# Performance work log

Measured on AMD Instinct MI355X. Metric: run time of the kernel, lower is better.

The kernel has to match this reference:

```python
"""Hybrid bidirectional encoder block (1 layer) with parallel gated token mixers and a PEER channel mixer.

Per layer l:
  h    = RMSNorm(x)
  proj = h @ W_in            single combined projection, columns partitioned into
                             [HGRN2 q | HGRN2 i | HGRN2 f_fwd | HGRN2 f_bwd | HGRN2 out-gate |
                              conv B | conv C | conv h | memory-attn q | 3 merge gates]
  A: bidirectional HGRN2 (4 heads, state 128x128, chunkwise), group RMSNorm, swish output gate
  B: short gated conv  y = B * conv3(C * h), centred depthwise width-3
  M: 4-head cross-attention into 256 memory tokens (mem)
  each branch projected to D_MODEL, merged with per-channel sigmoid gates, one output projection
  x    = x + W_out(sum_n sigmoid(g_n) * W_n(branch_n))
  x    = x + PEER(RMSNorm(x))   8 heads, product keys 128x128 -> 16384 single-neuron experts
  y    = RMSNorm_final(x)
Inputs: x (BATCH, SEQ, D_MODEL), mem (BATCH, 256, D_MODEL), per-layer weights.
Output: (BATCH, SEQ, D_MODEL).
"""
import jax, jax.numpy as jnp
from jax import lax

D_MODEL = 1024
BATCH = 16
SEQ = 2048
DEPTH = 1

EPS = 1e-6
N_MEM = 256
BRANCH_WIDTH = 512
N_BRANCH = 3
HG_HEADS = 4
HG_DK = 128
HG_DV = 128
HG_WIDTH = HG_HEADS * HG_DV
HG_CHUNK = 64
SC_WIDTH = BRANCH_WIDTH
SC_KERNEL = 3
MX_HEADS = 4
MX_HD = 128
MX_WIDTH = MX_HEADS * MX_HD
IN_SPLITS = tuple(BRANCH_WIDTH * i for i in range(1, 10))
IN_COLS = 9 * BRANCH_WIDTH + N_BRANCH * D_MODEL
PEER_HEADS = 8
PEER_NKEYS = 128
PEER_N = PEER_NKEYS * PEER_NKEYS
PEER_DQ = 256
PEER_TOPK = 16
PEER_TOKEN_BLOCK = 128


def rms_norm(x, g):
    xf = x.astype(jnp.float32)
    y = xf * lax.rsqrt(jnp.mean(xf * xf, axis=-1, keepdims=True) + EPS)
    return (y * g.astype(jnp.float32)).astype(x.dtype)


def hgrn2_chunk_scan(q, k, v, log_f):
    """Forward-direction HGRN2 recurrence in chunkwise form (float32).
    S_t = diag(f_t) S_{t-1} + k_t v_t^T,  o_t = S_t^T q_t.
    q, k, log_f: (B, S, H, DK); v: (B, S, H, DV) -> (B, S, H, DV)."""
    B, S, H, _ = q.shape
    C = HG_CHUNK
    n = S // C
    to_chunks = lambda t: t.reshape(B, n, C, H, t.shape[-1]).transpose(0, 3, 1, 2, 4)
    q, k, v, log_f = map(to_chunks, (q, k, v, log_f))
    G = jnp.cumsum(log_f, axis=3)
    G_ref = G[:, :, :, C // 2 - 1:C // 2, :]
    q_r = q * jnp.exp(G - G_ref)
    k_r = k * jnp.exp(G_ref - G)
    scores = jnp.einsum('bhncd,bhnsd->bhncs', q_r, k_r)
    mask = jnp.tril(jnp.ones((C, C), dtype=bool))
    intra = jnp.einsum('bhncs,bhnse->bhnce', jnp.where(mask, scores, 0.0), v)
    G_last = G[:, :, :, -1:, :]
    dS = jnp.einsum('bhncd,bhnce->bhnde', k * jnp.exp(G_last - G), v)
    decay = jnp.exp(G_last[:, :, :, 0, :])

    def step(S_prev, inp):
        dS_c, dec_c = inp
        return dec_c[..., None] * S_prev + dS_c, S_prev

    S0 = jnp.zeros((B, H, q.shape[-1], v.shape[-1]), jnp.float32)
    _, S_start = lax.scan(step, S0, (jnp.moveaxis(dS, 2, 0), jnp.moveaxis(decay, 2, 0)))
    S_start = jnp.moveaxis(S_start, 0, 2)
    inter = jnp.einsum('bhncd,bhnde->bhnce', q * jnp.exp(G), S_start)
    o = intra + inter
    return o.transpose(0, 2, 3, 1, 4).reshape(B, S, H, v.shape[-1])


def hgrn2_direction(q, v, z, lb, reverse):
    """One scan direction with its own forget-gate logits z and lower bound lb."""
    B, S = z.shape[:2]
    zf = z.astype(jnp.float32)
    log_f = jnp.log(lb + (1.0 - lb) * jax.nn.sigmoid(zf))
    k = (1.0 - lb) * jax.nn.sigmoid(-zf)
    heads = lambda t: t.reshape(B, S, HG_HEADS, HG_DK)
    args = (heads(q), heads(k), v.reshape(B, S, HG_HEADS, HG_DV), heads(log_f))
    if reverse:
        args = tuple(jnp.flip(t, axis=1) for t in args)
    o = hgrn2_chunk_scan(*args)
    return jnp.flip(o, axis=1) if reverse else o


def token_mixers(h, mem, w_in, lb, hg_norm_g, sc_conv_w, mem_norm_g, w_mem_kv, w_branch, w_out):
    B, S, _ = h.shape
    proj = h @ w_in
    hq, hi, hf_fwd, hf_bwd, hg, sb, sc, sh, mq, gates = jnp.split(proj, IN_SPLITS, axis=-1)

    q = jax.nn.silu(hq.astype(jnp.float32))
    v = hi.astype(jnp.float32)
    o = hgrn2_direction(q, v, hf_fwd, lb[0], False) + hgrn2_direction(q, v, hf_bwd, lb[1], True)
    o = o * lax.rsqrt(jnp.mean(o * o, axis=-1, keepdims=True) + EPS)
    y_hg = (o.reshape(B, S, HG_WIDTH) * hg_norm_g.astype(jnp.float32)
            * jax.nn.silu(hg.astype(jnp.float32))).astype(h.dtype)

    u = sc * sh
    conv = lax.conv_general_dilated(u, sc_conv_w[:, None, :], window_strides=(1,), padding='SAME',
                                    dimension_numbers=('NWC', 'WIO', 'NWC'),
                                    feature_group_count=SC_WIDTH)
    y_sc = sb * conv

    m = rms_norm(mem, mem_norm_g)
    mk, mv = jnp.split(m @ w_mem_kv, 2, axis=-1)
    qh = mq.reshape(B, S, MX_HEADS, MX_HD)
    kh = mk.reshape(B, N_MEM, MX_HEADS, MX_HD)
    vh = mv.reshape(B, N_MEM, MX_HEADS, MX_HD)
    logits = jnp.einsum('bshd,bmhd->bhsm', qh, kh).astype(jnp.float32) * (MX_HD ** -0.5)
    p = jax.nn.softmax(logits, axis=-1).astype(h.dtype)
    y_mx = jnp.einsum('bhsm,bmhd->bshd', p, vh).reshape(B, S, MX_WIDTH)

    branches = jnp.stack([y_hg, y_sc, y_mx], axis=2)
    projected = jnp.einsum('bsnc,ncd->bsnd', branches, w_branch)
    gate = jax.nn.sigmoid(gates.reshape(B, S, N_BRANCH, D_MODEL))
    merged = jnp.sum(gate * projected, axis=2)
    return merged @ w_out


def peer(h, w_q, sub_keys, u, v):
    """Product-key retrieval over PEER_N single-neuron experts."""
    B, S, D = h.shape
    T = B * S
    hf = h.reshape(T, D)
    q = (hf @ w_q).reshape(T, PEER_HEADS, 2, PEER_DQ // 2).astype(jnp.float32)
    s = jnp.einsum('thpd,hpkd->thpk', q, sub_keys.astype(jnp.float32))
    top_s, top_i = lax.top_k(s, PEER_TOPK)
    cand_s = (top_s[:, :, 0, :, None] + top_s[:, :, 1, None, :]).reshape(T, PEER_HEADS, -1)
    cand_i = (top_i[:, :, 0, :, None] * PEER_NKEYS + top_i[:, :, 1, None, :]).reshape(T, PEER_HEADS, -1)
    best_s, best_pos = lax.top_k(cand_s, PEER_TOPK)
    expert_idx = jnp.take_along_axis(cand_i, best_pos, axis=-1)
    gate = jax.nn.softmax(best_s, axis=-1).astype(h.dtype)

    nb = T // PEER_TOKEN_BLOCK

    def block(args):
        xb, idxb, gb = args
        ub = jnp.take(u, idxb, axis=0)
        act = jax.nn.gelu(jnp.einsum('td,thkd->thk', xb, ub), approximate=False)
        vb = jnp.take(v, idxb, axis=0)
        return jnp.einsum('thk,thkd->td', gb * act, vb)

    out = lax.map(block, (hf.reshape(nb, PEER_TOKEN_BLOCK, D),
                          expert_idx.reshape(nb, PEER_TOKEN_BLOCK, PEER_HEADS, PEER_TOPK),
                          gate.reshape(nb, PEER_TOKEN_BLOCK, PEER_HEADS, PEER_TOPK)))
    return out.reshape(B, S, D)


def setup_inputs(seed: int = 0) -> dict:
    key = jax.random.key(seed)
    ks = jax.random.split(key, 20)
    f32 = jnp.float32
    nrm = lambda k, shape, scale: jax.random.normal(k, shape, f32) * scale
    gain = lambda k, shape: 1.0 + 0.05 * jax.random.normal(k, shape, f32)
    return {
        "x": nrm(ks[0], (BATCH, SEQ, D_MODEL), 1.0),
        "mem": nrm(ks[1], (BATCH, N_MEM, D_MODEL), 1.0),
        "norm_mix_g": gain(ks[2], (DEPTH, D_MODEL)),
        "w_in": nrm(ks[3], (DEPTH, D_MODEL, IN_COLS), D_MODEL ** -0.5),
        "hg_lb": nrm(ks[4], (DEPTH + 1, 2, HG_WIDTH), 0.1),
        "hg_norm_g": gain(ks[5], (DEPTH, HG_WIDTH)),
        "sc_conv_w": nrm(ks[6], (DEPTH, SC_KERNEL, SC_WIDTH), SC_KERNEL ** -0.5),
        "mem_norm_g": gain(ks[7], (DEPTH, D_MODEL)),
        "w_mem_kv": nrm(ks[8], (DEPTH, D_MODEL, 2 * MX_WIDTH), D_MODEL ** -0.5),
        "w_branch": nrm(ks[9], (DEPTH, N_BRANCH, BRANCH_WIDTH, D_MODEL), BRANCH_WIDTH ** -0.5),
        "w_out": nrm(ks[10], (DEPTH, D_MODEL, D_MODEL), D_MODEL ** -0.5),
        "norm_ffn_g": gain(ks[11], (DEPTH, D_MODEL)),
        "peer_w_q": nrm(ks[12], (DEPTH, D_MODEL, PEER_HEADS * PEER_DQ), D_MODEL ** -0.5),
        "peer_sub_keys": nrm(ks[13], (DEPTH, PEER_HEADS, 2, PEER_NKEYS, PEER_DQ // 2), (PEER_DQ // 2) ** -0.5),
        "peer_u": nrm(ks[14], (DEPTH, PEER_N, D_MODEL), D_MODEL ** -0.5),
        "peer_v": nrm(ks[15], (DEPTH, PEER_N, D_MODEL), D_MODEL ** -0.5),
        "final_norm_g": gain(ks[16], (D_MODEL,)),
    }


def reference(x, mem, norm_mix_g, w_in, hg_lb, hg_norm_g, sc_conv_w, mem_norm_g, w_mem_kv,
              w_branch, w_out, norm_ffn_g, peer_w_q, peer_sub_keys, peer_u, peer_v, final_norm_g):
    lb_table = jnp.cumsum(jax.nn.softmax(hg_lb.astype(jnp.float32), axis=0), axis=0)
    for l in range(DEPTH):
        h = rms_norm(x, norm_mix_g[l])
        x = x + token_mixers(h, mem, w_in[l], lb_table[l], hg_norm_g[l], sc_conv_w[l],
                             mem_norm_g[l], w_mem_kv[l], w_branch[l], w_out[l])
        h = rms_norm(x, norm_ffn_g[l])
        x = x + peer(h, peer_w_q[l], peer_sub_keys[l], peer_u[l], peer_v[l])
    return rms_norm(x, final_norm_g)
```

## Files before the change

kernel.hip:

```cpp
#include <hip/hip_runtime.h>
#include <cstdio>
#include <cstdint>

#ifndef MK_N_LAUNCHES
#define MK_N_LAUNCHES 1
#endif

#define LAS __attribute__((address_space(3)))
#define GAS __attribute__((address_space(1)))
typedef unsigned short bf16;
typedef short bf16x8 __attribute__((ext_vector_type(8)));
typedef short s16x4 __attribute__((ext_vector_type(4)));
typedef short v4i16_t __attribute__((ext_vector_type(4)));
typedef float f32x2 __attribute__((ext_vector_type(2)));
typedef float f32x4 __attribute__((ext_vector_type(4)));
typedef float f32x16 __attribute__((ext_vector_type(16)));
typedef unsigned u32x2 __attribute__((ext_vector_type(2)));
typedef unsigned u32x4 __attribute__((ext_vector_type(4)));
typedef __bf16 bf16x2_t __attribute__((ext_vector_type(2)));
typedef GAS unsigned gu32;
#define RLX_AGENT __ATOMIC_RELAXED, __HIP_MEMORY_SCOPE_AGENT
#define DI __device__ __forceinline__

constexpr int D_MODEL = 1024, BATCH = 16, SEQ = 2048, T_ALL = BATCH * SEQ;
constexpr int NGRP = 2, BG = BATCH / NGRP, TG = BG * SEQ;
constexpr int PC = 7680;
constexpr int C_HQ = 0, C_HI = 512, C_FF = 1024, C_FB = 1536, C_HG = 2048, C_SB = 2560, C_SC = 3072, C_SH = 3584, C_MQ = 4096, C_GATE = 4608;
constexpr int NMEM = 256, CHUNK = 64, NCHUNK = SEQ / CHUNK;
constexpr float EPS = 1e-6f;

constexpr size_t MiB = 1u << 20;
constexpr size_t WS_CTL = 0, CTL_ZERO_BYTES = 1 * MiB;
constexpr size_t WS_LB = 1 * MiB;
constexpr size_t WS_SSP = 2 * MiB;
constexpr size_t WS_DEC = 4 * MiB;
constexpr size_t WS_WIN = 5 * MiB, WS_WKV = 20 * MiB, WS_WBR = 22 * MiB, WS_WOUT = 25 * MiB, WS_WQ = 27 * MiB, WS_KBD = 31 * MiB;
constexpr size_t WS_MN = 32 * MiB, WS_KMEM = 40 * MiB, WS_VT = 44 * MiB;
constexpr size_t WS_XG = 48 * MiB;
constexpr size_t WS_YHG = 112 * MiB, WS_YSC = 128 * MiB, WS_YMX = 144 * MiB;
constexpr size_t WS_DS = 160 * MiB;
constexpr size_t WS_MACC = 160 * MiB;
constexpr size_t WS_MERGED = 224 * MiB;
constexpr size_t WS_PROJ = 256 * MiB;
constexpr size_t WS_U = 496 * MiB, WS_V = 504 * MiB;
constexpr size_t WS_Q = 176 * MiB;
constexpr size_t WS_S = 256 * MiB;
constexpr size_t WS_PL = 448 * MiB;
constexpr size_t WS_END = 512 * MiB;
constexpr size_t OUT_SST = 64 * MiB;

constexpr int LDS_BYTES = 160 * 1024;
constexpr int MISC_OFF = LDS_BYTES - 512;
constexpr int NWAVES = 8;

DI unsigned f2bf(float f) { unsigned u = __builtin_bit_cast(unsigned, f); return (u + 0x7fffu + ((u >> 16) & 1u)) >> 16; }
DI unsigned pk2(float lo, float hi) { return f2bf(lo) | (f2bf(hi) << 16); }
DI float bf2f(unsigned short b) { return __builtin_bit_cast(float, (unsigned)b << 16); }
DI float bflo(unsigned w) { return __builtin_bit_cast(float, w << 16); }
DI float bfhi(unsigned w) { return __builtin_bit_cast(float, w & 0xffff0000u); }
DI float wave_sum(float v) {
#pragma unroll
    for (int o = 1; o < 64; o <<= 1) v += __shfl_xor(v, o);
    return v;
}
DI unsigned cvtpk(float lo, float hi) { f32x2 v = {lo, hi}; bf16x2_t b = __builtin_convertvector(v, bf16x2_t); return __builtin_bit_cast(unsigned, b); }
template <int CTRL> DI unsigned dpp_u(unsigned v) { return (unsigned)__builtin_amdgcn_update_dpp(0, (int)v, CTRL, 0xF, 0xF, false); }
template <int CTRL> DI float dpp_f(float v) { return __builtin_bit_cast(float, __builtin_amdgcn_update_dpp(0, __builtin_bit_cast(int, v), CTRL, 0xF, 0xF, false)); }
DI float bperm_f(int addr, float v) { return __builtin_bit_cast(float, __builtin_amdgcn_ds_bpermute(addr, __builtin_bit_cast(int, v))); }
DI unsigned row_max16(unsigned m) { m = max(m, dpp_u<0xB1>(m)); m = max(m, dpp_u<0x4E>(m)); m = max(m, dpp_u<0x141>(m)); return max(m, dpp_u<0x140>(m)); }
DI float row_sum16(float v) { v += dpp_f<0xB1>(v); v += dpp_f<0x4E>(v); v += dpp_f<0x141>(v); return v + dpp_f<0x140>(v); }

DI float fast_sig(float z) { return __builtin_amdgcn_rcpf(1.0f + __builtin_amdgcn_exp2f(-1.4426950408889634f * z)); }
DI float sigmoidf_(float z) { return 1.0f / (1.0f + __expf(-z)); }

namespace pg8 {
constexpr int BM = 256, BK = 64, HALF = 128, HTB = HALF * BK * 2, STAGE_BYTES = 8 * HTB, NXCD = 8, WGM = 8;
__host__ __device__ __forceinline__ int lds_byte(int r, int c) { const int st = (r >> 4) * 2 + (c >> 5), rr = r & 15, cc = c & 31, ob = rr * 64 + cc * 2; return st * 1024 + (ob ^ (((ob >> 9) & 1) << 5)); }
__host__ __device__ __forceinline__ void stage_rc(int b, int& R, int& C) { const int st = b / 1024, sb = b % 1024, swz = sb ^ (((sb >> 9) & 1) << 5); R = (st >> 1) * 16 + swz / 64; C = (st & 1) * 32 + (swz % 64) / 2; }
__host__ __device__ __forceinline__ int perm32(int rho) { const int n = rho >> 4, i = rho & 15; return 8 * (i >> 2) + 4 * n + (i & 3); }

struct Unit { int pm, pn, z; };
struct Gemm { int lda, ldb, K; };

struct StaticOrder {
    int nM, nN, nwg, G, c;
    __device__ void init(int M, int N, int G_, int c_) { nM = M / BM; nN = N / BM; nwg = nM * nN; G = G_; c = c_; }
    __device__ bool tile(int i, Unit& u) const {
        const long L = (long)i * G + c; if (L >= nwg) return false;
        int wgid = (int)L; { const int q = nwg / NXCD, r = nwg % NXCD, xcd = wgid % NXCD, off = wgid / NXCD; wgid = (xcd < r ? xcd * (q + 1) : r * (q + 1) + (xcd - r) * q) + off; }
        const int nig = WGM * nN, gid = wgid / nig, fm = gid * WGM, gsz = (nM - fm) < WGM ? (nM - fm) : WGM;
        u.pm = fm + ((wgid % nig) % gsz); u.pn = (wgid % nig) / gsz; u.z = 0; return true;
    }
};

DI unsigned cvt_pk_bf16(float lo, float hi) { return cvtpk(lo, hi); }

template <class Epi, class Sched, bool ALIGN_EPI, bool SP2>
DI void gemm_phase(LAS unsigned char* lds, const Gemm g, const Sched& S, const Epi& E) {
    int tid_ = threadIdx.x; asm volatile("" : "+v"(tid_));
    const int tid = tid_, wid = __builtin_amdgcn_readfirstlane(tid >> 6), lane = tid & 63, wr = wid >> 2, wc = wid & 3, fr = lane & 15, fq = lane >> 4;
    int K_ = g.K; asm volatile("" : "+s"(K_));
    const int K = K_, nt = K / BK;
    unsigned voffA[2], voffB[2];
#pragma unroll
    for (int i = 0; i < 2; ++i) { int R, C; stage_rc(tid * 16 + i * 8192, R, C); const int Rb = Epi::PERM ? ((R & ~31) + perm32(R & 31)) : R;
        voffA[i] = (unsigned)(R * g.lda + C) * 2u; voffB[i] = (unsigned)(Rb * g.ldb + C) * 2u; }
    const size_t kstep = (size_t)(BK * 2);
    const size_t hA = (size_t)HALF * g.lda * 2, hB = (size_t)HALF * g.ldb * 2;
    const unsigned ldsw = (unsigned)wid * 1024u;
    const int aoff = lds_byte(wr * 64 + fr, fq * 8), boff = lds_byte(wc * 32 + fr, fq * 8);
#define PG8_SA(b, h) (((b) * 2 + (h)) * HTB)
#define PG8_SB(b, h) ((4 + (b) * 2 + (h)) * HTB)
#define PG8_STAGE(bufoff, gbase, voff) do { _Pragma("unroll") for (int _i = 0; _i < 2; ++_i) \
        __builtin_amdgcn_global_load_lds((const unsigned*)((const char*)(gbase) + (voff)[_i]), (LAS unsigned*)(lds + (bufoff) + ldsw + _i * 8192), 16, 0, 0); } while (0)
#define PG8_LDA(dst, b, h) do { _Pragma("unroll") for (int m = 0; m < 4; ++m) _Pragma("unroll") for (int k = 0; k < 2; ++k) dst[m][k] = *(const LAS bf16x8*)(lds + PG8_SA(b, h) + aoff + m * 2048 + k * 1024); } while (0)
#define PG8_LDB(dst, b, h) do { _Pragma("unroll") for (int n = 0; n < 2; ++n) _Pragma("unroll") for (int k = 0; k < 2; ++k) dst[n][k] = *(const LAS bf16x8*)(lds + PG8_SB(b, h) + boff + n * 2048 + k * 1024); } while (0)
#define PG8_MMA(ai, bj, At, Bt) do { __builtin_amdgcn_s_setprio(1); _Pragma("unroll") for (int m = 0; m < 4; ++m) _Pragma("unroll") for (int n = 0; n < 2; ++n) _Pragma("unroll") for (int k = 0; k < 2; ++k) \
        acc[ai][bj][m][n] = __builtin_amdgcn_mfma_f32_16x16x32_bf16(Bt[n][k], At[m][k], acc[ai][bj][m][n], 0, 0, 0); __builtin_amdgcn_s_setprio(0); } while (0)
#define PG8_WAIT_V(n) asm volatile("s_waitcnt vmcnt(" #n ")" ::: "memory")
#define PG8_WAIT_L(n) asm volatile("s_waitcnt lgkmcnt(" #n ")" ::: "memory")
#define PG8_BAR __builtin_amdgcn_s_barrier()
#define PG8_SCHED __builtin_amdgcn_sched_barrier(0)
    Unit cur, nxt; int ui = 0;
    if (!S.next(0, cur)) return;
    f32x4 acc[2][2][4][2];
#pragma unroll
    for (int a = 0; a < 2; ++a)
#pragma unroll
        for (int b = 0; b < 2; ++b)
#pragma unroll
            for (int m = 0; m < 4; ++m)
#pragma unroll
                for (int n = 0; n < 2; ++n) acc[a][b][m][n] = (f32x4){0.f, 0.f, 0.f, 0.f};
    bf16x8 At[4][2], B0[2][2], B1[2][2];
    const char* cA = S.a_base(cur); const char* cB = S.b_base(cur);
    if constexpr (SP2) {
        PG8_STAGE(PG8_SB(0, 0), cB, voffB); PG8_STAGE(PG8_SB(0, 1), cB + hB, voffB); PG8_STAGE(PG8_SA(0, 0), cA, voffA); PG8_STAGE(PG8_SA(0, 1), cA + hA, voffA);
        if (wr == 1) PG8_BAR;
        PG8_WAIT_V(2); PG8_BAR;
        PG8_STAGE(PG8_SB(1, 0), cB + kstep, voffB); PG8_STAGE(PG8_SA(1, 0), cA + kstep, voffA); PG8_STAGE(PG8_SB(1, 1), cB + hB + kstep, voffB);
        PG8_WAIT_V(6); PG8_BAR;
    } else {
        PG8_STAGE(PG8_SB(0, 0), cB, voffB); PG8_STAGE(PG8_SA(0, 0), cA, voffA); PG8_STAGE(PG8_SB(0, 1), cB + hB, voffB); PG8_STAGE(PG8_SA(0, 1), cA + hA, voffA);
        if (wr == 1) PG8_BAR;
        PG8_WAIT_V(4); PG8_BAR;
        PG8_STAGE(PG8_SB(1, 0), cB + kstep, voffB); PG8_STAGE(PG8_SA(1, 0), cA + kstep, voffA); PG8_STAGE(PG8_SB(1, 1), cB + hB + kstep, voffB);
        PG8_WAIT_V(6); PG8_BAR;
    }
    for (;;) {
        const bool has_next = S.next(ui + 1, nxt);
        const char* nA = has_next ? S.a_base(nxt) : cA; const char* nB = has_next ? S.b_base(nxt) : cB;
        for (int t = 0; t < nt; t += 2) {
            const bool last = (t == nt - 2);
            const char* a1 = cA + (size_t)(t + 1) * kstep;
            const char* a2 = last ? nA : cA + (size_t)(t + 2) * kstep; const char* b2 = last ? nB : cB + (size_t)(t + 2) * kstep;
            const char* a3 = a2 + kstep; const char* b3 = b2 + kstep;
            if constexpr (SP2) {
            PG8_LDB(B0, 0, 0); PG8_LDB(B1, 0, 1); PG8_SCHED; PG8_LDA(At, 0, 0); PG8_STAGE(PG8_SA(1, 1), a1 + hA, voffA);
            PG8_WAIT_V(8); PG8_WAIT_L(0); PG8_BAR; PG8_MMA(0, 0, At, B0); PG8_MMA(0, 1, At, B1); PG8_BAR; PG8_SCHED;
            PG8_LDA(At, 0, 1); PG8_STAGE(PG8_SB(0, 0), b2, voffB); PG8_STAGE(PG8_SB(0, 1), b2 + hB, voffB); PG8_STAGE(PG8_SA(0, 0), a2, voffA);
            PG8_WAIT_V(8); PG8_WAIT_L(0); PG8_BAR; PG8_MMA(1, 0, At, B0); PG8_MMA(1, 1, At, B1); PG8_BAR; PG8_SCHED;
            PG8_LDB(B0, 1, 0); PG8_LDB(B1, 1, 1); PG8_SCHED; PG8_LDA(At, 1, 0); PG8_STAGE(PG8_SA(0, 1), a2 + hA, voffA);
            PG8_WAIT_V(8); PG8_WAIT_L(0); PG8_BAR; PG8_MMA(0, 0, At, B0); PG8_MMA(0, 1, At, B1); PG8_BAR; PG8_SCHED;
            PG8_LDA(At, 1, 1); PG8_STAGE(PG8_SB(1, 0), b3, voffB); PG8_STAGE(PG8_SB(1, 1), b3 + hB, voffB); PG8_STAGE(PG8_SA(1, 0), a3, voffA);
            PG8_WAIT_V(8); PG8_WAIT_L(0); PG8_BAR; PG8_MMA(1, 0, At, B0); PG8_MMA(1, 1, At, B1); PG8_BAR; PG8_SCHED;
            } else {
            PG8_LDB(B0, 0, 0); PG8_SCHED; PG8_LDA(At, 0, 0); PG8_STAGE(PG8_SA(1, 1), a1 + hA, voffA);
            PG8_WAIT_L(8); PG8_BAR; PG8_WAIT_L(0); PG8_MMA(0, 0, At, B0); PG8_BAR; PG8_SCHED;
            PG8_LDB(B1, 0, 1); PG8_STAGE(PG8_SB(0, 0), b2, voffB);
            PG8_BAR; PG8_WAIT_L(0); PG8_MMA(0, 1, At, B1); PG8_BAR;
            PG8_LDA(At, 0, 1); PG8_STAGE(PG8_SA(0, 0), a2, voffA);
            PG8_BAR; PG8_WAIT_L(0); PG8_MMA(1, 0, At, B0); PG8_BAR; PG8_SCHED;
            PG8_STAGE(PG8_SB(0, 1), b2 + hB, voffB);
            PG8_WAIT_V(6); PG8_BAR; PG8_MMA(1, 1, At, B1); PG8_BAR;
            PG8_LDB(B0, 1, 0); PG8_SCHED; PG8_LDA(At, 1, 0); PG8_STAGE(PG8_SA(0, 1), a2 + hA, voffA);
            PG8_WAIT_L(8); PG8_BAR; PG8_WAIT_L(0); PG8_MMA(0, 0, At, B0); PG8_BAR; PG8_SCHED;
            PG8_LDB(B1, 1, 1); PG8_STAGE(PG8_SB(1, 0), b3, voffB);
            PG8_BAR; PG8_WAIT_L(0); PG8_MMA(0, 1, At, B1); PG8_BAR;
            PG8_LDA(At, 1, 1); PG8_STAGE(PG8_SA(1, 0), a3, voffA);
            PG8_BAR; PG8_WAIT_L(0); PG8_MMA(1, 0, At, B0); PG8_BAR; PG8_SCHED;
            PG8_STAGE(PG8_SB(1, 1), b3 + hB, voffB);
            PG8_WAIT_V(6); PG8_BAR; PG8_MMA(1, 1, At, B1); PG8_BAR;
            }
        }
        if constexpr (ALIGN_EPI) { if (wr == 0) PG8_BAR; }
        E(acc, cur, wr, wc, fr, fq);
        if (!has_next) break;
#pragma unroll
        for (int a = 0; a < 2; ++a)
#pragma unroll
            for (int b = 0; b < 2; ++b)
#pragma unroll
                for (int m = 0; m < 4; ++m)
#pragma unroll
                    for (int n = 0; n < 2; ++n) acc[a][b][m][n] = (f32x4){0.f, 0.f, 0.f, 0.f};
        cur = nxt; cA = nA; cB = nB; ++ui;
        if constexpr (ALIGN_EPI) { if (wr == 1) PG8_BAR; }
    }
    PG8_WAIT_V(0);
    if constexpr (!ALIGN_EPI) { if (wr == 0) PG8_BAR; }
    PG8_BAR;
#undef PG8_SA
#undef PG8_SB
#undef PG8_STAGE
#undef PG8_LDA
#undef PG8_LDB
#undef PG8_MMA
#undef PG8_WAIT_V
#undef PG8_WAIT_L
#undef PG8_BAR
#undef PG8_SCHED
}
}

namespace pg8 {
struct PlainOrder : StaticOrder {
    const char* A; const char* Bt; size_t a_tile, b_tile;
    __device__ bool next(int i, Unit& u) const { return tile(i, u); }
    DI const char* a_base(const Unit& u) const { return A + (size_t)u.pm * a_tile; }
    DI const char* b_base(const Unit& u) const { return Bt + (size_t)u.pn * b_tile; }
};
struct InOrder : StaticOrder {
    const char* H; const char* Win; const char* Mn; const char* Wkv; int n_extra;
    __device__ bool next(int i, Unit& u) const {
        const long L = (long)i * G + c;
        if (L >= (long)nwg + n_extra) return false;
        Unit t; t.pm = 0; t.pn = 0; t.z = 0;
        const bool main_tile = L < nwg;
        if (main_tile) (void)tile(i, t);
        const int e = (int)(L - nwg);
        const int pm1 = e >> 1, pn1 = e & 1, pm2 = (e - 32) >> 4, pn2 = (e - 32) & 15; const bool k1 = e < 32;
        u.pm = main_tile ? t.pm : (k1 ? pm1 : pm2); u.pn = main_tile ? t.pn : (k1 ? pn1 : pn2); u.z = main_tile ? 0 : (k1 ? 1 : 2);
        return true;
    }
    DI const char* a_base(const Unit& u) const { const long d1 = Mn - H, d2 = (Wkv + (size_t)512 * 1024 * 2) - H; return H + ((u.z == 1) ? d1 : 0L) + ((u.z == 2) ? d2 : 0L) + (size_t)u.pm * (256 * 1024 * 2); }
    DI const char* b_base(const Unit& u) const { const long d1 = Wkv - Win, d2 = Mn - Win; return Win + ((u.z == 1) ? d1 : 0L) + ((u.z == 2) ? d2 : 0L) + (size_t)u.pn * (256 * 1024 * 2); }
};
struct EpiIn {
    static constexpr bool PERM = true;
    bf16* proj; bf16* kmem; bf16* vt;
    DI void operator()(const f32x4 (&acc)[2][2][4][2], const Unit& u, int wr, int wc, int fr, int fq) const {
        const long dk = kmem - proj, dv = vt - proj; bf16* O = proj + ((u.z == 1) ? dk : 0L) + ((u.z == 2) ? dv : 0L); const int ldc = PC + ((u.z == 1) ? 512 - PC : 0) + ((u.z == 2) ? BATCH * NMEM - PC : 0);
        const int row0 = u.pm * BM + wr * 64 + fr, col0 = u.pn * BM + wc * 32 + 8 * fq;
#pragma unroll
        for (int ai = 0; ai < 2; ++ai)
#pragma unroll
            for (int m = 0; m < 4; ++m) { bf16* rowp = O + (size_t)(row0 + ai * HALF + m * 16) * ldc + col0;
#pragma unroll
                for (int bj = 0; bj < 2; ++bj) { const f32x4 v0 = acc[ai][bj][m][0], v1 = acc[ai][bj][m][1];
                    u32x4 w; w.x = cvt_pk_bf16(v0[0], v0[1]); w.y = cvt_pk_bf16(v0[2], v0[3]); w.z = cvt_pk_bf16(v1[0], v1[1]); w.w = cvt_pk_bf16(v1[2], v1[3]);
                    *(u32x4*)(rowp + bj * HALF) = w; } }
    }
};
struct BranchOrder : StaticOrder {
    const char* Y; const char* Wb;
    __device__ bool next(int i, Unit& u) const { if (!tile(i / 3, u)) return false; u.z = i % 3; return true; }
    DI const char* a_base(const Unit& u) const { return Y + (size_t)u.z * (16 * MiB) + (size_t)u.pm * (256 * 512 * 2); }
    DI const char* b_base(const Unit& u) const { return Wb + (size_t)u.z * (1024 * 512 * 2) + (size_t)u.pn * (256 * 512 * 2); }
};
struct ScoreOrder : StaticOrder {
    const char* Q; const char* Kbd;
    __device__ bool next(int i, Unit& u) const { return tile(i, u); }
    DI const char* a_base(const Unit& u) const { return Q + (size_t)u.pm * (256 * 2048 * 2) + (size_t)u.pn * 512; }
    DI const char* b_base(const Unit& u) const { return Kbd + (size_t)u.pn * (256 * 256 * 2); }
};

struct EpiBf16 {
    static constexpr bool PERM = true;
    bf16* O; int ldc;
    DI void operator()(const f32x4 (&acc)[2][2][4][2], const Unit& u, int wr, int wc, int fr, int fq) const {
        const int row0 = u.pm * BM + wr * 64 + fr, col0 = u.pn * BM + wc * 32 + 8 * fq;
#pragma unroll
        for (int ai = 0; ai < 2; ++ai)
#pragma unroll
            for (int m = 0; m < 4; ++m) { bf16* rowp = O + (size_t)(row0 + ai * HALF + m * 16) * ldc + col0;
#pragma unroll
                for (int bj = 0; bj < 2; ++bj) { const f32x4 v0 = acc[ai][bj][m][0], v1 = acc[ai][bj][m][1];
                    u32x4 w; w.x = cvt_pk_bf16(v0[0], v0[1]); w.y = cvt_pk_bf16(v0[2], v0[3]); w.z = cvt_pk_bf16(v1[0], v1[1]); w.w = cvt_pk_bf16(v1[2], v1[3]);
                    *(u32x4*)(rowp + bj * HALF) = w; } }
    }
};
struct EpiQ {
    static constexpr bool PERM = true;
    bf16* O; int ldc; const float* ssp;
    DI void operator()(const f32x4 (&acc)[2][2][4][2], const Unit& u, int wr, int wc, int fr, int fq) const {
        const int row0 = u.pm * BM + wr * 64 + fr, col0 = u.pn * BM + wc * 32 + 8 * fq;
#pragma unroll
        for (int ai = 0; ai < 2; ++ai)
#pragma unroll
            for (int m = 0; m < 4; ++m) { const int row = row0 + ai * HALF + m * 16; const f32x4* sp = (const f32x4*)(ssp + (size_t)row * 16);
                const f32x4 s0 = sp[0], s1 = sp[1], s2 = sp[2], s3 = sp[3];
                const float ss = ((s0[0] + s0[1]) + (s0[2] + s0[3])) + ((s1[0] + s1[1]) + (s1[2] + s1[3])) + ((s2[0] + s2[1]) + (s2[2] + s2[3])) + ((s3[0] + s3[1]) + (s3[2] + s3[3]));
                const float rs = 1.0f / sqrtf(ss * (1.0f / 1024.0f) + EPS);
                bf16* rowp = O + (size_t)row * ldc + col0;
#pragma unroll
                for (int bj = 0; bj < 2; ++bj) { const f32x4 v0 = acc[ai][bj][m][0] * rs, v1 = acc[ai][bj][m][1] * rs;
                    u32x4 w; w.x = cvt_pk_bf16(v0[0], v0[1]); w.y = cvt_pk_bf16(v0[2], v0[3]); w.z = cvt_pk_bf16(v1[0], v1[1]); w.w = cvt_pk_bf16(v1[2], v1[3]);
                    *(u32x4*)(rowp + bj * HALF) = w; }
                asm volatile("" ::: "memory"); }
    }
};
struct EpiF32 {
    static constexpr bool PERM = false;
    float* C; int ldc;
    DI void operator()(const f32x4 (&acc)[2][2][4][2], const Unit& u, int wr, int wc, int fr, int fq) const {
        const int row0 = u.pm * BM + wr * 64 + fr, col0 = u.pn * BM + wc * 32 + 4 * fq;
#pragma unroll
        for (int ai = 0; ai < 2; ++ai)
#pragma unroll
            for (int m = 0; m < 4; ++m) { float* rowp = C + (size_t)(row0 + ai * HALF + m * 16) * ldc + col0;
#pragma unroll
                for (int bj = 0; bj < 2; ++bj)
#pragma unroll
                    for (int n = 0; n < 2; ++n) *(f32x4*)(rowp + bj * HALF + n * 16) = acc[ai][bj][m][n]; }
    }
};
struct EpiBranch {
    static constexpr bool PERM = true;
    const bf16* proj; bf16* gbuf; bf16* merged;
    DI void operator()(const f32x4 (&acc)[2][2][4][2], const Unit& u, int wr, int wc, int fr, int fq) const {
        const int row0 = u.pm * BM + wr * 64 + fr, col0 = u.pn * BM + wc * 32 + 8 * fq;
#pragma unroll
        for (int ai = 0; ai < 2; ++ai)
#pragma unroll
            for (int m = 0; m < 4; ++m) { const int row = row0 + ai * HALF + m * 16;
#pragma unroll
                for (int bj = 0; bj < 2; ++bj) { const int col = col0 + bj * HALF;
                    const u32x4 gw = *(const u32x4*)(proj + (size_t)row * PC + C_GATE + u.z * 1024 + col);
                    f32x4 v0 = acc[ai][bj][m][0], v1 = acc[ai][bj][m][1];
                    v0[0] *= fast_sig(bflo(gw.x)); v0[1] *= fast_sig(bfhi(gw.x)); v0[2] *= fast_sig(bflo(gw.y)); v0[3] *= fast_sig(bfhi(gw.y));
                    v1[0] *= fast_sig(bflo(gw.z)); v1[1] *= fast_sig(bfhi(gw.z)); v1[2] *= fast_sig(bflo(gw.w)); v1[3] *= fast_sig(bfhi(gw.w));
                    const size_t off = (size_t)row * 1024 + col;
                    if (u.z == 2) { const u32x4 p0 = *(const u32x4*)(gbuf + off), p1 = *(const u32x4*)(gbuf + (size_t)TG * 1024 + off);
                        v0[0] += bflo(p0.x) + bflo(p1.x); v0[1] += bfhi(p0.x) + bfhi(p1.x); v0[2] += bflo(p0.y) + bflo(p1.y); v0[3] += bfhi(p0.y) + bfhi(p1.y);
                        v1[0] += bflo(p0.z) + bflo(p1.z); v1[1] += bfhi(p0.z) + bfhi(p1.z); v1[2] += bflo(p0.w) + bflo(p1.w); v1[3] += bfhi(p0.w) + bfhi(p1.w); }
                    u32x4 w; w.x = cvt_pk_bf16(v0[0], v0[1]); w.y = cvt_pk_bf16(v0[2], v0[3]); w.z = cvt_pk_bf16(v1[0], v1[1]); w.w = cvt_pk_bf16(v1[2], v1[3]);
                    *(u32x4*)((u.z == 2 ? merged : gbuf + (size_t)u.z * TG * 1024) + off) = w; }
                asm volatile("" ::: "memory"); }
    }
};
struct EpiOut {
    static constexpr bool PERM = true;
    const float* x; float* x1; bf16* xg; const float* gffn; float* ssp;
    DI void operator()(const f32x4 (&acc)[2][2][4][2], const Unit& u, int wr, int wc, int fr, int fq) const {
        const int row0 = u.pm * BM + wr * 64 + fr, col0 = u.pn * BM + wc * 32 + 8 * fq;
        f32x4 g0[2], g1[2];
#pragma unroll
        for (int bj = 0; bj < 2; ++bj) { g0[bj] = *(const f32x4*)(gffn + col0 + bj * HALF); g1[bj] = *(const f32x4*)(gffn + col0 + bj * HALF + 4); }
#pragma unroll
        for (int ai = 0; ai < 2; ++ai)
#pragma unroll
            for (int m = 0; m < 4; ++m) { const int row = row0 + ai * HALF + m * 16; float ss = 0.f;
#pragma unroll
                for (int bj = 0; bj < 2; ++bj) { const size_t off = (size_t)row * 1024 + col0 + bj * HALF;
                    const f32x4 v0 = acc[ai][bj][m][0] + *(const f32x4*)(x + off), v1 = acc[ai][bj][m][1] + *(const f32x4*)(x + off + 4);
                    *(f32x4*)(x1 + off) = v0; *(f32x4*)(x1 + off + 4) = v1;
                    ss += (v0[0] * v0[0] + v0[1] * v0[1]) + (v0[2] * v0[2] + v0[3] * v0[3]) + (v1[0] * v1[0] + v1[1] * v1[1]) + (v1[2] * v1[2] + v1[3] * v1[3]);
                    const f32x4 a = v0 * g0[bj], b = v1 * g1[bj];
                    u32x4 w; w.x = cvt_pk_bf16(a[0], a[1]); w.y = cvt_pk_bf16(a[2], a[3]); w.z = cvt_pk_bf16(b[0], b[1]); w.w = cvt_pk_bf16(b[2], b[3]);
                    *(u32x4*)(xg + off) = w; }
                ss += __shfl_xor(ss, 16); ss += __shfl_xor(ss, 32);
                if (fq == 0) ssp[(size_t)row * 16 + u.pn * 4 + wc] = ss;
                asm volatile("" ::: "memory"); }
    }
};
}

#define XB_TMO      128
#define XB_XCNT(j)  (256  + 64 * (j))
#define XB_XSUB(j)  (1280 + 64 * (j))
#define XB_XGEN(j)  (2304 + 64 * (j))
#define XB_TOP      3328
#define XB_TOPGEN   3392
#define XCD_BAR_WORDS 3456
#define XB_SPIN_CAP (1u << 18)
constexpr int CW_BAR = 4096;

DI unsigned xb_ld(unsigned* p)              { return __hip_atomic_load(p, __ATOMIC_RELAXED, __HIP_MEMORY_SCOPE_AGENT); }
DI unsigned xb_add(unsigned* p, unsigned v) { return __hip_atomic_fetch_add(p, v, __ATOMIC_RELAXED, __HIP_MEMORY_SCOPE_AGENT); }
DI unsigned xb_xcc_id() { return (unsigned)__builtin_amdgcn_s_getreg((3 << 11) | 20) & 0xFu; }
#define XB_SPIN(cond, bar) do { unsigned _sp = 0; while (cond) { __builtin_amdgcn_s_sleep(1); \
    if ((++_sp & 255u) == 0u) { if (xb_ld(&(bar)[XB_TMO])) break; if (_sp > XB_SPIN_CAP) { atomicAdd(&(bar)[XB_TMO], 1u); break; } } } } while (0)

struct XcdBarrier { unsigned* bar; unsigned x; volatile LAS unsigned* st; };

DI XcdBarrier xcd_barrier_post(unsigned* bar, volatile LAS unsigned* st) {
    XcdBarrier b; b.bar = bar; b.x = xb_xcc_id(); b.st = st;
    if (threadIdx.x == 0) (void)xb_add(&bar[XB_XCNT(b.x)], 1u);
    return b;
}
DI void xcd_barrier_complete(unsigned* bar, unsigned x, unsigned& nloc, unsigned& nx) {
    const unsigned G = gridDim.x * gridDim.y * gridDim.z;
    unsigned sum, cnt, mine, sp = 0u;
    for (;;) {
        sum = 0u; cnt = 0u; mine = 0u;
#pragma unroll
        for (unsigned j = 0; j < 16; ++j) { const unsigned c = xb_ld(&bar[XB_XCNT(j)]); sum += c; cnt += (c > 0u) ? 1u : 0u; mine = (j == x) ? c : mine; }
        if (sum == G) break;
        __builtin_amdgcn_s_sleep(1);
        if ((++sp & 255u) == 0u) { if (xb_ld(&bar[XB_TMO])) break; if (sp > XB_SPIN_CAP) { atomicAdd(&bar[XB_TMO], 1u); break; } }
    }
    nloc = mine > 0u ? mine : 1u; nx = cnt > 0u ? cnt : 1u;
}
DI void xcd_barrier(const XcdBarrier& b) {
    asm volatile("s_waitcnt vmcnt(0)" ::: "memory");
    __syncthreads();
    if (threadIdx.x == 0) {
        unsigned* bar = b.bar;
        __builtin_amdgcn_s_waitcnt(0);
        unsigned nloc = b.st[0], nx = b.st[1];
        if (nloc == 0u) { xcd_barrier_complete(bar, b.x, nloc, nx); b.st[0] = nloc; b.st[1] = nx; }
        const unsigned old = xb_add(&bar[XB_XSUB(b.x)], 1u);
        const unsigned gen = old / nloc;
        if (old + 1u == (gen + 1u) * nloc) {
            __builtin_amdgcn_fence(__ATOMIC_RELEASE, "agent");
            asm volatile("s_waitcnt vmcnt(0)" ::: "memory");
            const unsigned og = xb_add(&bar[XB_TOP], 1u);
            const unsigned tg = og / nx;
            if (og + 1u == (tg + 1u) * nx) xb_add(&bar[XB_TOPGEN], 1u);
            else XB_SPIN(xb_ld(&bar[XB_TOPGEN]) == tg, bar);
            __builtin_amdgcn_fence(__ATOMIC_ACQUIRE, "agent");
            xb_add(&bar[XB_XGEN(b.x)], 1u);
            asm volatile("s_waitcnt vmcnt(0)" ::: "memory");
        } else {
            XB_SPIN(xb_ld(&bar[XB_XGEN(b.x)]) == gen, bar);
            __builtin_amdgcn_fence(__ATOMIC_ACQUIRE, "agent");
            asm volatile("s_waitcnt vmcnt(0)" ::: "memory");
        }
    }
    __syncthreads();
}

struct Frame {
    LAS unsigned char* lds;
    int tid, lane, wave;
    DI void refresh() { int t = threadIdx.x; asm volatile("" : "+v"(t)); tid = t; lane = t & 63; wave = __builtin_amdgcn_readfirstlane(t >> 6); }
    int vcu, G;
    const float *x, *mem, *norm_mix_g, *w_in, *hg_lb, *hg_norm_g, *sc_conv_w, *mem_norm_g, *w_mem_kv, *w_branch, *w_out, *norm_ffn_g, *peer_w_q, *peer_sub_keys, *peer_u, *peer_v, *final_norm_g;
    float* out; unsigned char* ws;
};

DI void p0_transpose_item(const float* W, int K, int N, bf16* WT, LAS float* scr, int item, int lane) {
    const int nblk = N / 32, kb = item / nblk, nb = item % nblk, k0 = 64 * kb, n0 = 32 * nb;
#pragma unroll 8
    for (int i = 0; i < 32; ++i) { const int kk = 2 * i + (lane >> 5); scr[kk * 33 + (lane & 31)] = W[(size_t)(k0 + kk) * N + n0 + (lane & 31)]; }
    asm volatile("s_waitcnt lgkmcnt(0)" ::: "memory");
    const int c = lane & 7;
#pragma unroll
    for (int j = 0; j < 4; ++j) { const int n = (lane >> 3) + 8 * j; const LAS float* s = scr + (8 * c) * 33 + n;
        u32x4 o; o.x = pk2(s[0 * 33], s[1 * 33]); o.y = pk2(s[2 * 33], s[3 * 33]); o.z = pk2(s[4 * 33], s[5 * 33]); o.w = pk2(s[6 * 33], s[7 * 33]);
        *(u32x4*)(WT + (size_t)(n0 + n) * K + k0 + 8 * c) = o; }
    asm volatile("s_waitcnt lgkmcnt(0)" ::: "memory");
}
DI void rms_row_to_bf16(const float* xrow, const float* g, bf16* orow, int lane) {
    const f32x4* xr = (const f32x4*)xrow + lane; const f32x4* gr = (const f32x4*)g + lane;
    f32x4 v[4]; float s = 0.f;
#pragma unroll
    for (int j = 0; j < 4; ++j) { v[j] = xr[64 * j]; s += (v[j].x * v[j].x + v[j].y * v[j].y) + (v[j].z * v[j].z + v[j].w * v[j].w); }
    const float rstd = 1.0f / sqrtf(wave_sum(s) * (1.f / 1024.f) + EPS);
    unsigned long long* o8 = (unsigned long long*)orow + lane;
#pragma unroll
    for (int j = 0; j < 4; ++j) { const f32x4 gg = gr[64 * j]; const f32x4 y = v[j] * rstd * gg;
        o8[64 * j] = (unsigned long long)pk2(y.x, y.y) | ((unsigned long long)pk2(y.z, y.w) << 32); }
}
DI void p0_prologue(Frame& F) {
    F.refresh();
    LAS float* scr = (LAS float*)(F.lds + F.wave * 16384);
    const int gw = F.vcu * NWAVES + F.wave, NGW = F.G * NWAVES;
    unsigned char* ws = F.ws;
    constexpr int I_IN = (1024 / 64) * (PC / 32), I_KV = (1024 / 64) * (1024 / 32), I_BR = (512 / 64) * (1024 / 32), I_OUT = (1024 / 64) * (1024 / 32), I_Q = (1024 / 64) * (2048 / 32);
    constexpr int NITEMS = I_IN + I_KV + 3 * I_BR + I_OUT + I_Q;
    for (int it = gw; it < NITEMS; it += NGW) {
        int r = it;
        if (r < I_IN) { p0_transpose_item(F.w_in, 1024, PC, (bf16*)(ws + WS_WIN), scr, r, F.lane); continue; } r -= I_IN;
        if (r < I_KV) { p0_transpose_item(F.w_mem_kv, 1024, 1024, (bf16*)(ws + WS_WKV), scr, r, F.lane); continue; } r -= I_KV;
        if (r < 3 * I_BR) { const int n = r / I_BR; p0_transpose_item(F.w_branch + (size_t)n * 512 * 1024, 512, 1024, (bf16*)(ws + WS_WBR) + (size_t)n * 1024 * 512, scr, r % I_BR, F.lane); continue; } r -= 3 * I_BR;
        if (r < I_OUT) { p0_transpose_item(F.w_out, 1024, 1024, (bf16*)(ws + WS_WOUT), scr, r, F.lane); continue; } r -= I_OUT;
        p0_transpose_item(F.peer_w_q, 1024, 2048, (bf16*)(ws + WS_WQ), scr, r, F.lane);
    }
    const int gt = F.vcu * 512 + F.tid, NGT = F.G * 512;
    for (int it = gt; it < 8 * 256 * 32; it += NGT) {
        const int c8 = it & 31, row = (it >> 5) & 255, h = it >> 13, p = row >> 7, key = row & 127;
        u32x4 o = (u32x4){0u, 0u, 0u, 0u};
        if ((c8 >> 4) == p) { const float* s = F.peer_sub_keys + (((size_t)(h * 2 + p) * 128 + key) * 128 + (c8 & 15) * 8);
            const f32x4 a = *(const f32x4*)s, b = *(const f32x4*)(s + 4); o.x = pk2(a.x, a.y); o.y = pk2(a.z, a.w); o.z = pk2(b.x, b.y); o.w = pk2(b.z, b.w); }
        *(u32x4*)((bf16*)(ws + WS_KBD) + ((size_t)(h * 256 + row) * 256 + c8 * 8)) = o;
    }
    for (int it = gt; it < 1024; it += NGT) { const float a0 = F.hg_lb[it], a1 = F.hg_lb[1024 + it]; const float m = fmaxf(a0, a1); const float e0 = __expf(a0 - m), e1 = __expf(a1 - m);
        ((float*)(ws + WS_LB))[it] = e0 / (e0 + e1); }
    for (int m = gw; m < BATCH * NMEM; m += NGW) rms_row_to_bf16(F.mem + (size_t)m * 1024, F.mem_norm_g, (bf16*)(ws + WS_MN) + (size_t)m * 1024, F.lane);
    for (int m = gw; m < T_ALL; m += NGW) rms_row_to_bf16(F.x + (size_t)m * 1024, F.norm_mix_g, (bf16*)(ws + WS_XG) + (size_t)m * 1024, F.lane);
}

DI s16x4 tr16(const LAS unsigned char* p) { return __builtin_bit_cast(s16x4, __builtin_amdgcn_ds_read_tr16_b64_v4i16((LAS v4i16_t*)p)); }
DI bf16x8 cat8(s16x4 lo, s16x4 hi) { return __builtin_shufflevector(lo, hi, 0, 1, 2, 3, 4, 5, 6, 7); }
#define MFMA32(a, b, c) __builtin_amdgcn_mfma_f32_32x32x16_bf16((a), (b), (c), 0, 0, 0)
DI int crow(int reg, int h) { return (reg & 3) + 8 * (reg >> 2) + 4 * h; }
DI bf16x8 pack8(const f32x16& x, int s) {
    u32x4 p; p.x = cvtpk(x[8 * s], x[8 * s + 1]); p.y = cvtpk(x[8 * s + 2], x[8 * s + 3]); p.z = cvtpk(x[8 * s + 4], x[8 * s + 5]); p.w = cvtpk(x[8 * s + 6], x[8 * s + 7]);
    return __builtin_bit_cast(bf16x8, p);
}
constexpr int TS = 272;

DI void stage_tile(LAS unsigned char* tile, const bf16* src, int tid) {
#pragma unroll
    for (int i = 0; i < 2; ++i) { const int id = tid + 512 * i, c = id >> 4, ch = id & 15;
        *(LAS u32x4*)(tile + c * TS + ch * 16) = *(const u32x4*)(src + (size_t)c * PC + ch * 8); }
}
DI float touch_tile(const bf16* src, int i128) { return *(const float*)(src + (size_t)(i128 >> 1) * PC + (i128 & 1) * 64); }
DI void gate8(const LAS unsigned char* zt, int dp, int ts, f32x2 lb, f32x2 (&L)[8], f32x2 (&kk)[8], f32x2 (&lf)[8]) {
    f32x2 run = (f32x2){0.f, 0.f}; const f32x2 oml = 1.0f - lb;
#pragma unroll
    for (int i = 0; i < 8; ++i) { const unsigned w = *(const LAS unsigned*)(zt + (8 * ts + i) * TS + 4 * dp);
        const f32x2 sg = (f32x2){fast_sig(bflo(w)), fast_sig(bfhi(w))}; const f32x2 f = lb + oml * sg;
        lf[i] = (f32x2){__builtin_amdgcn_logf(f.x), __builtin_amdgcn_logf(f.y)}; kk[i] = oml * (1.0f - sg); run += lf[i]; L[i] = run; }
}
DI f32x2 exp2x2(f32x2 v) { return (f32x2){__builtin_amdgcn_exp2f(v.x), __builtin_amdgcn_exp2f(v.y)}; }
struct SliceSums { f32x2 offf, offb, glf, glb, greff, grefb; };
DI SliceSums slice_sums(const LAS float* tot, int dp, int ts) {
    SliceSums r; f32x2 tf[8], tb[8];
#pragma unroll
    for (int j = 0; j < 8; ++j) { tf[j] = *(const LAS f32x2*)(tot + j * 128 + 2 * dp); tb[j] = *(const LAS f32x2*)(tot + (8 + j) * 128 + 2 * dp); }
    r.offf = (f32x2){0.f, 0.f}; r.offb = (f32x2){0.f, 0.f};
#pragma unroll
    for (int j = 0; j < 8; ++j) { if (j < ts) r.offf += tf[j]; if (j > ts) r.offb += tb[j]; }
    r.greff = (tf[0] + tf[1]) + (tf[2] + tf[3]); r.glf = r.greff + ((tf[4] + tf[5]) + (tf[6] + tf[7]));
    r.grefb = (tb[4] + tb[5]) + (tb[6] + tb[7]); r.glb = r.grefb + ((tb[0] + tb[1]) + (tb[2] + tb[3]));
    return r;
}

DI void hgrn_a_item(Frame& F, int item, bool has_next) {
    F.refresh();
    constexpr int T_V = 0, T_KF = 17408, T_KB = 34816, TOT = 52224;
    LAS unsigned char* lds = F.lds;
    const int n = item & 31, h = (item >> 5) & 3, b = item >> 7;
    const bf16* proj = (const bf16*)(F.ws + WS_PROJ) + ((size_t)b * SEQ + n * CHUNK) * PC;
    const int tid = F.tid, dp = tid & 63, ts = F.wave;
    const float* lbp = (const float*)(F.ws + WS_LB);
    const f32x2 lbf = *(const f32x2*)(lbp + h * 128 + 2 * dp), lbb = *(const f32x2*)(lbp + 512 + h * 128 + 2 * dp);
    stage_tile(lds + T_V, proj + C_HI + h * 128, tid); stage_tile(lds + T_KF, proj + C_FF + h * 128, tid); stage_tile(lds + T_KB, proj + C_FB + h * 128, tid);
    float tch = 0.f;
    if (has_next) { const bf16* pn = proj + (size_t)CHUNK * PC + h * 128; const int i128 = tid & 127, wsel = tid >> 7; tch = touch_tile(pn + (wsel == 0 ? C_HI : wsel == 1 ? C_FF : C_FB), i128); }
    __syncthreads();
    f32x2 Lf[8], kf[8], lff[8], Lb[8], kb[8], lfb[8];
    gate8(lds + T_KF, dp, ts, lbf, Lf, kf, lff);
    gate8(lds + T_KB, dp, ts, lbb, Lb, kb, lfb);
    LAS float* tot = (LAS float*)(lds + TOT);
    *(LAS f32x2*)(tot + ts * 128 + 2 * dp) = Lf[7]; *(LAS f32x2*)(tot + (8 + ts) * 128 + 2 * dp) = Lb[7];
    asm volatile("" :: "v"(tch));
    __syncthreads();
    const SliceSums ss = slice_sums(tot, dp, ts);
    const f32x2 tbq = Lb[7];
#pragma unroll
    for (int i = 0; i < 8; ++i) { const int c = 8 * ts + i;
        const f32x2 G = ss.offf + Lf[i]; const f32x2 kd = kf[i] * exp2x2(ss.glf - G);
        const f32x2 Gb = ss.offb + (tbq - Lb[i] + lfb[i]); const f32x2 kdb = kb[i] * exp2x2(ss.glb - Gb);
        *(LAS unsigned*)(lds + T_KF + c * TS + 4 * dp) = cvtpk(kd.x, kd.y); *(LAS unsigned*)(lds + T_KB + c * TS + 4 * dp) = cvtpk(kdb.x, kdb.y); }
    if (ts == 0) { float* dec = (float*)(F.ws + WS_DEC) + (size_t)item * 256; *(f32x2*)(dec + 2 * dp) = exp2x2(ss.glf); *(f32x2*)(dec + 128 + 2 * dp) = exp2x2(ss.glb); }
    __syncthreads();
    const int w = F.wave, lane = F.lane, r = lane & 31, hh = lane >> 5, blk = (lane >> 4) & 1, q = (lane & 15) >> 2, p = lane & 3;
    const int dt = w >> 1, et0 = (w & 1) * 2;
#pragma unroll
    for (int dir = 0; dir < 2; ++dir) { const int TK = dir ? T_KB : T_KF;
#pragma unroll
        for (int e2 = 0; e2 < 2; ++e2) { const int et = et0 + e2; f32x16 acc;
#pragma unroll
            for (int i = 0; i < 16; ++i) acc[i] = 0.f;
#pragma unroll
            for (int ks = 0; ks < 4; ++ks) {
                const LAS unsigned char* ap = lds + TK + (16 * ks + 8 * hh + q) * TS + (32 * dt + 16 * blk + 4 * p) * 2;
                const LAS unsigned char* bp = lds + T_V + (16 * ks + 8 * hh + q) * TS + (32 * et + 16 * blk + 4 * p) * 2;
                const bf16x8 a = cat8(tr16(ap), tr16(ap + 4 * TS)), bq = cat8(tr16(bp), tr16(bp + 4 * TS));
                acc = MFMA32(a, bq, acc); }
            bf16* dsb = (bf16*)(F.ws + WS_DS) + ((size_t)(item * 2 + dir) * 128 + 32 * et + r) * 128 + 32 * dt + 4 * hh;
#pragma unroll
            for (int g4 = 0; g4 < 4; ++g4) { u32x2 wv; wv.x = cvtpk(acc[4 * g4], acc[4 * g4 + 1]); wv.y = cvtpk(acc[4 * g4 + 2], acc[4 * g4 + 3]); *(u32x2*)(dsb + 8 * g4) = wv; } } }
    __syncthreads();
}

DI void hgrn_scan(Frame& F) {
    F.refresh();
    const bf16* dS = (const bf16*)(F.ws + WS_DS); bf16* Sst = (bf16*)((unsigned char*)F.out + OUT_SST); const float* dec = (const float*)(F.ws + WS_DEC);
    const int gt = F.vcu * 512 + F.tid, NGT = F.G * 512;
    for (int id = gt; id < BG * 4 * 2 * 128 * 32; id += NGT) {
        const int d4 = id & 31, e = (id >> 5) & 127, dir = (id >> 12) & 1, bh = id >> 13;
        f32x4 S = (f32x4){0.f, 0.f, 0.f, 0.f};
#pragma unroll 4
        for (int s = 0; s < 32; ++s) { const int n = dir ? 31 - s : s, item = bh * 32 + n;
            const size_t off = ((size_t)(item * 2 + dir) * 128 + e) * 128 + d4 * 4;
            u32x2 o; o.x = cvtpk(S.x, S.y); o.y = cvtpk(S.z, S.w); *(u32x2*)(Sst + off) = o;
            const f32x4 dc = *(const f32x4*)(dec + (size_t)(item * 2 + dir) * 128 + d4 * 4);
            const u32x2 wv = *(const u32x2*)(dS + off);
            S.x = dc.x * S.x + bflo(wv.x); S.y = dc.y * S.y + bfhi(wv.x); S.z = dc.z * S.z + bflo(wv.y); S.w = dc.w * S.w + bfhi(wv.y); }
    }
}

DI void hgrn_c_item(Frame& F, int item, bool has_next) {
    F.refresh();
    constexpr int T_QRF = 0, T_KRF = 17408, T_QGF = 34816, T_QRB = 52224, T_KRB = 69632, T_QGB = 87040, T_V = 104448, TOT = 121856, O_OFF = 0, OS = 132;
    LAS unsigned char* lds = F.lds;
    const int n = item & 31, h = (item >> 5) & 3, b = item >> 7;
    const size_t row0 = (size_t)b * SEQ + n * CHUNK;
    const bf16* proj = (const bf16*)(F.ws + WS_PROJ) + row0 * PC;
    const int tid = F.tid, dp = tid & 63, ts = F.wave;
    const float* lbp = (const float*)(F.ws + WS_LB);
    const f32x2 lbf = *(const f32x2*)(lbp + h * 128 + 2 * dp), lbb = *(const f32x2*)(lbp + 512 + h * 128 + 2 * dp);
    stage_tile(lds + T_V, proj + C_HI + h * 128, tid); stage_tile(lds + T_KRF, proj + C_FF + h * 128, tid); stage_tile(lds + T_KRB, proj + C_FB + h * 128, tid); stage_tile(lds + T_QRF, proj + C_HQ + h * 128, tid);
    float tch = 0.f, tch2 = 0.f;
    if (has_next) { const bf16* pn = proj + (size_t)CHUNK * PC + h * 128; const int i128 = tid & 127, wsel = tid >> 7; tch = touch_tile(pn + (wsel == 0 ? C_HI : wsel == 1 ? C_FF : wsel == 2 ? C_FB : C_HQ), i128);
        tch2 = *(const float*)((const unsigned char*)F.out + OUT_SST + (size_t)(item + 1) * 65536 + (size_t)tid * 128); }
    __syncthreads();
    f32x2 qv[8];
#pragma unroll
    for (int i = 0; i < 8; ++i) { const unsigned w = *(const LAS unsigned*)(lds + T_QRF + (8 * ts + i) * TS + 4 * dp); const float z0 = bflo(w), z1 = bfhi(w); qv[i] = (f32x2){z0 * fast_sig(z0), z1 * fast_sig(z1)}; }
    f32x2 Lf[8], kf[8], lff[8], Lb[8], kb[8], lfb[8];
    gate8(lds + T_KRF, dp, ts, lbf, Lf, kf, lff);
    gate8(lds + T_KRB, dp, ts, lbb, Lb, kb, lfb);
    LAS float* tot = (LAS float*)(lds + TOT);
    *(LAS f32x2*)(tot + ts * 128 + 2 * dp) = Lf[7]; *(LAS f32x2*)(tot + (8 + ts) * 128 + 2 * dp) = Lb[7];
    asm volatile("" :: "v"(tch), "v"(tch2));
    __syncthreads();
    {
        const SliceSums ss = slice_sums(tot, dp, ts);
        const f32x2 tbq = Lb[7];
#pragma unroll
        for (int i = 0; i < 8; ++i) { const int c = 8 * ts + i; const int o = c * TS + 4 * dp;
            const f32x2 G = ss.offf + Lf[i]; const f32x2 x = G - ss.greff;
            const f32x2 qr = qv[i] * exp2x2(x), kr = kf[i] * exp2x2(-x), qg = qv[i] * exp2x2(G);
            *(LAS unsigned*)(lds + T_QRF + o) = cvtpk(qr.x, qr.y); *(LAS unsigned*)(lds + T_KRF + o) = cvtpk(kr.x, kr.y); *(LAS unsigned*)(lds + T_QGF + o) = cvtpk(qg.x, qg.y);
            const f32x2 Gb = ss.offb + (tbq - Lb[i] + lfb[i]); const f32x2 xb = Gb - ss.grefb;
            const f32x2 qrb = qv[i] * exp2x2(xb), krb = kb[i] * exp2x2(-xb), qgb = qv[i] * exp2x2(Gb);
            *(LAS unsigned*)(lds + T_QRB + o) = cvtpk(qrb.x, qrb.y); *(LAS unsigned*)(lds + T_KRB + o) = cvtpk(krb.x, krb.y); *(LAS unsigned*)(lds + T_QGB + o) = cvtpk(qgb.x, qgb.y); }
    }
    __syncthreads();
    const int w = F.wave, lane = F.lane, r = lane & 31, hh = lane >> 5, blk = (lane >> 4) & 1, q = (lane & 15) >> 2, p = lane & 3;
    const int ct = w >> 2, et = w & 3;
    const bf16* Sst = (const bf16*)((const unsigned char*)F.out + OUT_SST);
    f32x16 o;
#pragma unroll
    for (int i = 0; i < 16; ++i) o[i] = 0.f;
#pragma unroll
    for (int dir = 0; dir < 2; ++dir) { const int TQR = dir ? T_QRB : T_QRF, TKR = dir ? T_KRB : T_KRF, TQG = dir ? T_QGB : T_QGF;
#pragma unroll
        for (int st = 0; st < 2; ++st) {
            if (dir == 0 ? (st > ct) : (st < ct)) continue;
            f32x16 X;
#pragma unroll
            for (int i = 0; i < 16; ++i) X[i] = 0.f;
#pragma unroll
            for (int ks = 0; ks < 8; ++ks) { const bf16x8 a = *(const LAS bf16x8*)(lds + TKR + (32 * st + r) * TS + (16 * ks + 8 * hh) * 2), bq = *(const LAS bf16x8*)(lds + TQR + (32 * ct + r) * TS + (16 * ks + 8 * hh) * 2);
                X = MFMA32(a, bq, X); }
            const int cc = 32 * ct + r;
#pragma unroll
            for (int i = 0; i < 16; ++i) { const int s = 32 * st + crow(i, hh); const bool keep = dir == 0 ? (s <= cc) : (s >= cc); X[i] = keep ? X[i] : 0.f; }
#pragma unroll
            for (int s2 = 0; s2 < 2; ++s2) { const bf16x8 xs = pack8(X, s2);
                const LAS unsigned char* vp = lds + T_V + (32 * st + 16 * s2 + 4 * hh + q) * TS + (32 * et + 16 * blk + 4 * p) * 2;
                const bf16x8 pb = cat8(tr16(vp), tr16(vp + 8 * TS));
                o = MFMA32(xs, pb, o); }
        }
        const bf16* sp = Sst + ((size_t)(item * 2 + dir) * 128 + 32 * et + r) * 128 + 8 * hh;
#pragma unroll
        for (int ks = 0; ks < 8; ++ks) { const bf16x8 a = *(const LAS bf16x8*)(lds + TQG + (32 * ct + r) * TS + (16 * ks + 8 * hh) * 2); const bf16x8 bq = *(const bf16x8*)(sp + 16 * ks);
            o = MFMA32(a, bq, o); }
    }
    unsigned hw[8];
#pragma unroll
    for (int k = 0; k < 8; ++k) hw[k] = *(const unsigned*)(proj + (size_t)(8 * w + k) * PC + C_HG + h * 128 + 2 * lane);
    __syncthreads();
    LAS float* O = (LAS float*)(lds + O_OFF);
#pragma unroll
    for (int i = 0; i < 16; ++i) O[(32 * ct + crow(i, hh)) * OS + 32 * et + r] = o[i];
    __syncthreads();
    const f32x2 gn = *(const f32x2*)(F.hg_norm_g + h * 128 + 2 * lane);
    bf16* yhg = (bf16*)(F.ws + WS_YHG);
    const int a16 = (lane ^ 16) << 2, a32 = (lane ^ 32) << 2;
#pragma unroll
    for (int k = 0; k < 8; ++k) { const int c = 8 * w + k; const f32x2 v = *(const LAS f32x2*)(O + c * OS + 2 * lane);
        float ss = row_sum16(v.x * v.x + v.y * v.y); ss += bperm_f(a16, ss); ss += bperm_f(a32, ss);
        const float rstd = __builtin_amdgcn_rsqf(ss * (1.0f / 128.0f) + EPS);
        const float z0 = bflo(hw[k]), z1 = bfhi(hw[k]);
        const float y0 = v.x * rstd * gn.x * (z0 * fast_sig(z0)), y1 = v.y * rstd * gn.y * (z1 * fast_sig(z1));
        *(unsigned*)(yhg + (row0 + c) * 512 + h * 128 + 2 * lane) = cvtpk(y0, y1); }
    __syncthreads();
}

DI void attn_item(Frame& F, int g, int item) {
    F.refresh();
    constexpr int KS = 272, VS = 528, K_OFF = 0, V_OFF = 69632;
    LAS unsigned char* lds = F.lds;
    const int qb = item & 7, h = (item >> 3) & 3, b = item >> 5, bglob = g * BG + b;
    const bf16* Km = (const bf16*)(F.ws + WS_KMEM) + (size_t)bglob * 256 * 512 + h * 128;
    const bf16* VT = (const bf16*)(F.ws + WS_VT) + (size_t)(h * 128) * 4096 + bglob * 256;
    const int tid = F.tid;
#pragma unroll
    for (int i = 0; i < 8; ++i) { const int id = tid + 512 * i, key = id >> 4, ch = id & 15;
        *(LAS u32x4*)(lds + K_OFF + key * KS + ch * 16) = *(const u32x4*)(Km + (size_t)key * 512 + ch * 8); }
#pragma unroll
    for (int i = 0; i < 8; ++i) { const int id = tid + 512 * i, e = id >> 5, ch = id & 31;
        *(LAS u32x4*)(lds + V_OFF + e * VS + ch * 16) = *(const u32x4*)(VT + (size_t)e * 4096 + ch * 8); }
    __syncthreads();
    const int w = F.wave, lane = F.lane, r = lane & 31, hh = lane >> 5;
    const size_t qrow0 = (size_t)b * SEQ + qb * 256 + w * 32;
    const bf16* proj = (const bf16*)(F.ws + WS_PROJ);
    bf16x8 qf[8];
#pragma unroll
    for (int ks = 0; ks < 8; ++ks) qf[ks] = *(const bf16x8*)(proj + (qrow0 + r) * PC + C_MQ + h * 128 + 16 * ks + 8 * hh);
    const float scale = 0.08838834764831845f;
    float m_run = -INFINITY, l_run = 0.f;
#pragma unroll 1
    for (int kt = 0; kt < 8; ++kt) {
        f32x16 X;
#pragma unroll
        for (int i = 0; i < 16; ++i) X[i] = 0.f;
#pragma unroll
        for (int ks = 0; ks < 8; ++ks) { const bf16x8 a = *(const LAS bf16x8*)(lds + K_OFF + (32 * kt + r) * KS + (16 * ks + 8 * hh) * 2); X = MFMA32(a, qf[ks], X); }
        float tm = X[0];
#pragma unroll
        for (int i = 1; i < 16; ++i) tm = fmaxf(tm, X[i]);
        tm *= scale;
        const float mn = fmaxf(m_run, tm); float ls = 0.f;
#pragma unroll
        for (int i = 0; i < 16; ++i) ls += __expf(X[i] * scale - mn);
        l_run = l_run * __expf(m_run - mn) + ls; m_run = mn;
    }
    { const float mo = __shfl_xor(m_run, 32), lo = __shfl_xor(l_run, 32); const float m = fmaxf(m_run, mo);
      l_run = l_run * __expf(m_run - m) + lo * __expf(mo - m); m_run = m; }
    const float inv_l = 1.0f / l_run;
    f32x16 O[4];
#pragma unroll
    for (int e = 0; e < 4; ++e)
#pragma unroll
        for (int i = 0; i < 16; ++i) O[e][i] = 0.f;
#pragma unroll 1
    for (int kt = 0; kt < 8; ++kt) {
        f32x16 X;
#pragma unroll
        for (int i = 0; i < 16; ++i) X[i] = 0.f;
#pragma unroll
        for (int ks = 0; ks < 8; ++ks) { const bf16x8 a = *(const LAS bf16x8*)(lds + K_OFF + (32 * kt + r) * KS + (16 * ks + 8 * hh) * 2); X = MFMA32(a, qf[ks], X); }
#pragma unroll
        for (int i = 0; i < 16; ++i) X[i] = __expf(X[i] * scale - m_run) * inv_l;
#pragma unroll
        for (int s2 = 0; s2 < 2; ++s2) { const bf16x8 xs = pack8(X, s2);
#pragma unroll
            for (int e = 0; e < 4; ++e) { const LAS unsigned char* vp = lds + V_OFF + (32 * e + r) * VS + (32 * kt + 16 * s2 + 4 * hh) * 2;
                const bf16x8 pb = cat8(*(const LAS s16x4*)vp, *(const LAS s16x4*)(vp + 16));
                O[e] = MFMA32(xs, pb, O[e]); } }
    }
    bf16* ymx = (bf16*)(F.ws + WS_YMX);
#pragma unroll
    for (int e = 0; e < 4; ++e)
#pragma unroll
        for (int i = 0; i < 16; ++i) ymx[(qrow0 + crow(i, hh)) * 512 + h * 128 + 32 * e + r] = (bf16)f2bf(O[e][i]);
    __syncthreads();
}

DI void conv_phase(Frame& F) {
    F.refresh();
    const bf16* proj = (const bf16*)(F.ws + WS_PROJ); bf16* ysc = (bf16*)(F.ws + WS_YSC); const float* cw = F.sc_conv_w;
    const int gt = F.vcu * 512 + F.tid, NGT = F.G * 512;
    for (int id = gt; id < TG * 64; id += NGT) {
        const int c8 = id & 63, t = id >> 6, ts = t & (SEQ - 1);
        const bf16* pr = proj + (size_t)t * PC + c8 * 8;
        const u32x4 z4 = (u32x4){0u, 0u, 0u, 0u};
        const u32x4 sb = *(const u32x4*)(pr + C_SB), c1 = *(const u32x4*)(pr + C_SC), h1 = *(const u32x4*)(pr + C_SH);
        const u32x4 c0 = ts > 0 ? *(const u32x4*)(pr - PC + C_SC) : z4, h0 = ts > 0 ? *(const u32x4*)(pr - PC + C_SH) : z4;
        const u32x4 c2 = ts < SEQ - 1 ? *(const u32x4*)(pr + PC + C_SC) : z4, h2 = ts < SEQ - 1 ? *(const u32x4*)(pr + PC + C_SH) : z4;
        const f32x4 wa0 = *(const f32x4*)(cw + c8 * 8), wa1 = *(const f32x4*)(cw + c8 * 8 + 4), wb0 = *(const f32x4*)(cw + 512 + c8 * 8), wb1 = *(const f32x4*)(cw + 512 + c8 * 8 + 4),
                    wc0 = *(const f32x4*)(cw + 1024 + c8 * 8), wc1 = *(const f32x4*)(cw + 1024 + c8 * 8 + 4);
        float y[8];
#pragma unroll
        for (int k = 0; k < 4; ++k) {
            const float w0l = k < 2 ? wa0[2 * k] : wa1[2 * k - 4], w0h = k < 2 ? wa0[2 * k + 1] : wa1[2 * k - 3];
            const float w1l = k < 2 ? wb0[2 * k] : wb1[2 * k - 4], w1h = k < 2 ? wb0[2 * k + 1] : wb1[2 * k - 3];
            const float w2l = k < 2 ? wc0[2 * k] : wc1[2 * k - 4], w2h = k < 2 ? wc0[2 * k + 1] : wc1[2 * k - 3];
            y[2 * k]     = bflo(sb[k]) * (w0l * (bflo(c0[k]) * bflo(h0[k])) + w1l * (bflo(c1[k]) * bflo(h1[k])) + w2l * (bflo(c2[k]) * bflo(h2[k])));
            y[2 * k + 1] = bfhi(sb[k]) * (w0h * (bfhi(c0[k]) * bfhi(h0[k])) + w1h * (bfhi(c1[k]) * bfhi(h1[k])) + w2h * (bfhi(c2[k]) * bfhi(h2[k]))); }
        u32x4 o; o.x = cvtpk(y[0], y[1]); o.y = cvtpk(y[2], y[3]); o.z = cvtpk(y[4], y[5]); o.w = cvtpk(y[6], y[7]);
        *(u32x4*)(ysc + (size_t)t * 512 + c8 * 8) = o;
    }
}

DI unsigned ord_key(float v, int idx) { unsigned u = __builtin_bit_cast(unsigned, v); u ^= (u >> 31) ? 0xFFFFFFFFu : 0x80000000u; return (u & 0xFFFFFF80u) | (unsigned)(127 - idx); }
DI float key_val(unsigned k) { unsigned u = k & 0xFFFFFF80u; u = (u & 0x80000000u) ? (u ^ 0x80000000u) : ~u; return __builtin_bit_cast(float, u); }
DI float dot2bf(unsigned a, unsigned b, float c) { return __builtin_amdgcn_fdot2_f32_bf16(__builtin_bit_cast(bf16x2_t, a), __builtin_bit_cast(bf16x2_t, b), c, false); }
DI float dot8(const u32x4& a, const u32x4& b, float c) { c = dot2bf(a.x, b.x, c); c = dot2bf(a.y, b.y, c); c = dot2bf(a.z, b.z, c); return dot2bf(a.w, b.w, c); }
__host__ __device__ constexpr int cand_off(int i) { return i == 0 ? 0 : i == 1 ? 16 : i == 2 ? 24 : i == 3 ? 29 : i == 4 ? 33 : i == 5 ? 36 : i == 6 ? 38 : i == 7 ? 40 : 34 + i; }
__host__ __device__ constexpr int cand_i(int c) { return c < 16 ? 0 : c < 24 ? 1 : c < 29 ? 2 : c < 33 ? 3 : c < 36 ? 4 : c < 38 ? 5 : c < 40 ? 6 : c < 42 ? 7 : c - 34; }
__host__ __device__ constexpr int cand_pos(int c) { return cand_i(c) * 16 + (c - cand_off(cand_i(c))); }

#define PEER_CE(i, j) do { const unsigned hi_ = max(k[i], k[j]), lo_ = min(k[i], k[j]); k[i] = hi_; k[j] = lo_; } while (0)
DI void peer_topk_first(const float* srow, LAS float* ssc, LAS unsigned char* six, int lane) {
    const int gq = lane >> 4, li = lane & 15;
    const float* sl = srow + (gq >> 1) * 256 + (gq & 1) * 128 + li * 8;
    f32x4 nva = *(const f32x4*)sl, nvb = *(const f32x4*)(sl + 4);
#pragma unroll 1
    for (int hp = 0; hp < 4; ++hp) {
        const f32x4 va = nva, vb = nvb;
        if (hp < 3) { nva = *(const f32x4*)(sl + 512 * (hp + 1)); nvb = *(const f32x4*)(sl + 512 * (hp + 1) + 4); }
        unsigned k[8];
        k[0] = ord_key(va.x, li * 8 + 0); k[1] = ord_key(va.y, li * 8 + 1); k[2] = ord_key(va.z, li * 8 + 2); k[3] = ord_key(va.w, li * 8 + 3);
        k[4] = ord_key(vb.x, li * 8 + 4); k[5] = ord_key(vb.y, li * 8 + 5); k[6] = ord_key(vb.z, li * 8 + 6); k[7] = ord_key(vb.w, li * 8 + 7);
        PEER_CE(0, 1); PEER_CE(2, 3); PEER_CE(4, 5); PEER_CE(6, 7); PEER_CE(0, 2); PEER_CE(1, 3); PEER_CE(4, 6); PEER_CE(5, 7); PEER_CE(1, 2); PEER_CE(5, 6);
        PEER_CE(0, 4); PEER_CE(1, 5); PEER_CE(2, 6); PEER_CE(3, 7); PEER_CE(2, 4); PEER_CE(3, 5); PEER_CE(1, 2); PEER_CE(3, 4); PEER_CE(5, 6);
        unsigned mine = 0u;
#pragma unroll
        for (int rd = 0; rd < 16; ++rd) {
            const unsigned m = row_max16(k[0]);
            mine = (li == rd) ? m : mine;
            const bool wn = (k[0] == m);
            k[0] = wn ? k[1] : k[0]; k[1] = wn ? k[2] : k[1]; k[2] = wn ? k[3] : k[2]; k[3] = wn ? k[4] : k[3];
            k[4] = wn ? k[5] : k[4]; k[5] = wn ? k[6] : k[5]; k[6] = wn ? k[7] : k[6]; k[7] = wn ? 0u : k[7];
        }
        const int o = ((2 * hp + (gq >> 1)) * 2 + (gq & 1)) * 16 + li;
        ssc[o] = key_val(mine); six[o] = (unsigned char)(127u - (mine & 127u));
    }
}
DI void peer_topk_second(const LAS float* ssc, const LAS unsigned char* six, LAS int* widx, LAS float* wgate, int lane, int emask, int hd_lo, int hd_hi) {
    const int grp = lane >> 4, li = lane & 15;
    const int ri = li <= 1 ? 0 : li <= 8 ? li - 1 : 8, j0 = li == 1 ? 8 : 0;
    const int L = li <= 2 ? 8 : li == 3 ? 5 : li == 4 ? 4 : li == 5 ? 3 : li <= 8 ? 2 : li == 9 ? 8 : 0;
    const bool tail = li >= 9;
    const unsigned tag0 = tail ? 255u - 128u : 255u - (unsigned)(16 * ri + j0), tstep = tail ? 16u : 1u;
#pragma unroll 1
    for (int hd0 = hd_lo; hd0 < hd_hi; hd0 += 4) {
        const int hd = hd0 + grp;
        const LAS float* A = ssc + (hd * 2) * 16; const LAS float* B = A + 16;
        const LAS float* xp = tail ? A + 8 : B + j0;
        const float y = tail ? B[0] : A[ri];
        const f32x4 x0 = *(const LAS f32x4*)xp, x1 = *(const LAS f32x4*)(xp + 4);
        unsigned k[8];
#pragma unroll
        for (int jj = 0; jj < 8; ++jj) { const float v = (jj < 4 ? x0[jj & 3] : x1[jj & 3]) + y; unsigned u = __builtin_bit_cast(unsigned, v); u ^= (u >> 31) ? 0xFFFFFFFFu : 0x80000000u;
            k[jj] = jj < L ? ((u & 0xFFFFFF00u) | (tag0 - (unsigned)jj * tstep)) : 0u; }
        unsigned mine = 0u;
#pragma unroll
        for (int rd = 0; rd < 16; ++rd) {
            const unsigned m = row_max16(k[0]);
            mine = (li == rd) ? m : mine;
            const bool wn = (k[0] == m);
            k[0] = wn ? k[1] : k[0]; k[1] = wn ? k[2] : k[1]; k[2] = wn ? k[3] : k[2]; k[3] = wn ? k[4] : k[3];
            k[4] = wn ? k[5] : k[4]; k[5] = wn ? k[6] : k[5]; k[6] = wn ? k[7] : k[6]; k[7] = wn ? 0u : k[7];
        }
        const int tg_ = 255 - (int)(mine & 255u), ci = tg_ >> 4, cj = tg_ & 15;
        const float cs = A[ci] + B[cj];
        const int ia = (int)six[(hd * 2) * 16 + ci], ib = (int)six[(hd * 2 + 1) * 16 + cj];
        float mx = cs; mx = fmaxf(mx, dpp_f<0xB1>(mx)); mx = fmaxf(mx, dpp_f<0x4E>(mx)); mx = fmaxf(mx, dpp_f<0x141>(mx)); mx = fmaxf(mx, dpp_f<0x140>(mx));
        const float ev = __builtin_amdgcn_exp2f((cs - mx) * 1.4426950408889634f);
        const float sum = row_sum16(ev);
        if (hd < hd_hi) { widx[hd * 16 + li] = ((ia * 128 + ib) & emask) * 512  ; wgate[hd * 16 + li] = ev * __builtin_amdgcn_rcpf(sum); }
    }
}
#undef PEER_CE

constexpr float PEER_QSTEP = 0.35f;
constexpr float PEER_U_SCALE = 32.0f / PEER_QSTEP;
constexpr float PEER_UF4_SCALE = 64.0f;
constexpr float PEER_H4_SCALE = 2.0f;
#ifndef PEER_VACT
#define PEER_VACT 8
#endif
#ifndef PROBE_VMASK
#define PROBE_VMASK 0xFFFFFFFFu
#endif
constexpr int PEER_REC_WORDS = 160;
constexpr int PEER_VW_BYTES = 16896;
static_assert(8 * PEER_VW_BYTES <= MISC_OFF && PEER_VW_BYTES % 256 == 0, "PEER LDS map");
DI void glds16s_x4(const void* sbase, unsigned v0, unsigned v1, unsigned v2, unsigned v3, unsigned lds_dst) { unsigned keep;
    asm volatile("s_mov_b32 %0, m0\n\ts_mov_b32 m0, %6\n\ts_nop 0\n\tglobal_load_lds_dwordx4 %1, %5\n\tglobal_load_lds_dwordx4 %2, %5 offset:1024\n\tglobal_load_lds_dwordx4 %3, %5 offset:2048\n\tglobal_load_lds_dwordx4 %4, %5 offset:3072\n\ts_mov_b32 m0, %0"
                 : "=&s"(keep) : "v"(v0), "v"(v1), "v"(v2), "v"(v3), "s"(sbase), "s"(lds_dst) : "memory"); }
typedef int i32x2 __attribute__((ext_vector_type(2)));
typedef int i32x4 __attribute__((ext_vector_type(4)));
typedef int i32x8 __attribute__((ext_vector_type(8)));
#define PEER_LOADIDX(tile) do { const LAS int* ip_ = sidx + 16 * (tile) + (lane >> 5); _Pragma("unroll") for (int j_ = 0; j_ < 8; ++j_) nx[j_] = (unsigned)ip_[2 * j_]; } while (0)

constexpr int PEER_URT = 4;
constexpr int PEER_USLOT_OFF = 0, PEER_UFLAG_OFF = 8192, PEER_ULIST_OFF = 8256, PEER_UHROW_OFF = 13376, PEER_URING_OFF = 15616, PEER_URING_BYTES = PEER_URT * 8192;
static_assert(PEER_ULIST_OFF + 4 * 1280 <= PEER_UHROW_OFF && PEER_UHROW_OFF + 4 * 512 <= PEER_URING_OFF && PEER_URING_OFF % 256 == 0 && PEER_URING_OFF + 4 * PEER_URING_BYTES <= MISC_OFF, "PEER U-phase LDS map");
DI void peer_u_phase(Frame& F, int tg) {
    F.refresh();
    __syncthreads();
    const int lane = F.lane, wv = F.wave, grp = lane >> 4;
    volatile LAS unsigned* flags = (volatile LAS unsigned*)(F.lds + PEER_UFLAG_OFF);
    if (F.tid < 8) flags[F.tid] = 0u;
    __syncthreads();
    const int pr = wv & 3, TSTEP = 4 * F.G;
    if (wv < 4) {
        LAS float* ssc = (LAS float*)(F.lds + PEER_ULIST_OFF + pr * 1280); LAS unsigned char* six = F.lds + PEER_ULIST_OFF + pr * 1280 + 1024;
        int k = 0;
#pragma unroll 1
        for (int tl = F.vcu + F.G * pr; tl < TG; tl += TSTEP, ++k) {
            const float* srow = (const float*)(F.ws + WS_S) + (size_t)tl * 2048;
            float tch0 = 0.f;
            if (tl + TSTEP < TG) tch0 = (srow + (size_t)TSTEP * 2048)[lane * 32];
            peer_topk_first(srow, ssc, six, lane);
            const int slot = 2 * pr + (k & 1);
            while (flags[slot] != 0u) __builtin_amdgcn_s_sleep(2);
            asm volatile("" ::: "memory");
            peer_topk_second(ssc, six, (LAS int*)(F.lds + PEER_USLOT_OFF + slot * 1024), (LAS float*)(F.lds + PEER_USLOT_OFF + slot * 1024 + 512), lane, 16383, 0, 8);
            asm volatile("s_waitcnt lgkmcnt(0)" :: "v"(tch0) : "memory");
            if (lane == 0) flags[slot] = 1u;
        }
    } else {
        LAS unsigned char* hrow = F.lds + PEER_UHROW_OFF + pr * 512;
        LAS unsigned char* ring = F.lds + PEER_URING_OFF + pr * PEER_URING_BYTES; const unsigned ringb = (unsigned)(uintptr_t)ring;
        const unsigned char* Ub = F.ws + WS_U;
        unsigned usw[4];
#pragma unroll
        for (int q = 0; q < 4; ++q) usw[q] = 16u * (unsigned)((lane & 31) ^ (2 * q + (lane >> 5))) + (4096u - 1024u * q);
        const LAS unsigned char* uadr[4];
#pragma unroll
        for (int j = 0; j < 4; ++j) uadr[j] = ring + (lane & 15) * 512 + 64 * (j ^ ((lane & 15) >> 2)) + 16 * (grp ^ (lane & 3));
#define PEER_ISSUE8U(tile) do { const unsigned rs_ = (unsigned)__builtin_amdgcn_readfirstlane((int)(ringb + (unsigned)((tile) % PEER_URT) * 8192u)); \
            glds16s_x4(Ub - 4096, nx[0] + usw[0], nx[1] + usw[1], nx[2] + usw[2], nx[3] + usw[3], rs_); \
            glds16s_x4(Ub - 4096, nx[4] + (usw[0] ^ 128u), nx[5] + (usw[1] ^ 128u), nx[6] + (usw[2] ^ 128u), nx[7] + (usw[3] ^ 128u), rs_ + 4096u); } while (0)
        float nssp = 0.f; u32x4 nw0 = {0u, 0u, 0u, 0u}, nw1 = {0u, 0u, 0u, 0u};
#define PEER_ALOAD(tl_) do { const size_t t_ = (size_t)tg * TG + (tl_); nssp = ((const float*)(F.ws + WS_SSP) + t_ * 16)[lane & 15]; \
            const bf16* xr_ = (const bf16*)(F.ws + WS_XG) + t_ * 1024 + 16 * lane; nw0 = *(const u32x4*)xr_; nw1 = *(const u32x4*)(xr_ + 8); } while (0)
        const int tl0 = F.vcu + F.G * pr;
        if (tl0 < TG) PEER_ALOAD(tl0);
        int k = 0;
#pragma unroll 1
        for (int tl = tl0; tl < TG; tl += TSTEP, ++k) {
            const size_t t = (size_t)tg * TG + tl;
            const float hs = __builtin_amdgcn_rsqf(row_sum16(nssp) * (1.0f / 1024.0f) + EPS) * PEER_H4_SCALE;
            { const u32x4 w0 = nw0, w1 = nw1; u32x2 hq;
              hq.x = __builtin_amdgcn_cvt_scalef32_pk_fp4_f32(0u, bflo(w0[0]) * hs, bfhi(w0[0]) * hs, 1.0f, 0); hq.x = __builtin_amdgcn_cvt_scalef32_pk_fp4_f32(hq.x, bflo(w0[1]) * hs, bfhi(w0[1]) * hs, 1.0f, 1);
              hq.x = __builtin_amdgcn_cvt_scalef32_pk_fp4_f32(hq.x, bflo(w0[2]) * hs, bfhi(w0[2]) * hs, 1.0f, 2); hq.x = __builtin_amdgcn_cvt_scalef32_pk_fp4_f32(hq.x, bflo(w0[3]) * hs, bfhi(w0[3]) * hs, 1.0f, 3);
              hq.y = __builtin_amdgcn_cvt_scalef32_pk_fp4_f32(0u, bflo(w1[0]) * hs, bfhi(w1[0]) * hs, 1.0f, 0); hq.y = __builtin_amdgcn_cvt_scalef32_pk_fp4_f32(hq.y, bflo(w1[1]) * hs, bfhi(w1[1]) * hs, 1.0f, 1);
              hq.y = __builtin_amdgcn_cvt_scalef32_pk_fp4_f32(hq.y, bflo(w1[2]) * hs, bfhi(w1[2]) * hs, 1.0f, 2); hq.y = __builtin_amdgcn_cvt_scalef32_pk_fp4_f32(hq.y, bflo(w1[3]) * hs, bfhi(w1[3]) * hs, 1.0f, 3);
              *(LAS u32x2*)(hrow + 8 * lane) = hq; }
            i32x4 hA[8];
#pragma unroll
            for (int ks = 0; ks < 8; ++ks) hA[ks] = *(const LAS i32x4*)(hrow + 64 * ks + 16 * grp);
            if (tl + TSTEP < TG) PEER_ALOAD(tl + TSTEP);
            const int slot = 2 * pr + (k & 1);
            const LAS int* sidx = (const LAS int*)(F.lds + PEER_USLOT_OFF + slot * 1024); const LAS float* sgate = (const LAS float*)(F.lds + PEER_USLOT_OFF + slot * 1024 + 512);
            while (flags[slot] != 1u) __builtin_amdgcn_s_sleep(2);
            asm volatile("" ::: "memory");
            unsigned nx[8];
#pragma unroll
            for (int tt = 0; tt < PEER_URT; ++tt) { PEER_LOADIDX(tt); PEER_ISSUE8U(tt); }
            PEER_LOADIDX(PEER_URT);
            float dotA = 0.f, dotB = 0.f;
#pragma unroll 1
            for (int tt = 0; tt < 8; ++tt) {
                const int rp = (tt % PEER_URT) * 8192, left = 7 - tt < PEER_URT - 1 ? 7 - tt : PEER_URT - 1;
                if (left >= 3) asm volatile("s_waitcnt vmcnt(24)" ::: "memory"); else if (left == 2) asm volatile("s_waitcnt vmcnt(16)" ::: "memory"); else if (left == 1) asm volatile("s_waitcnt vmcnt(8)" ::: "memory"); else asm volatile("s_waitcnt vmcnt(0)" ::: "memory");
                f32x4 acc = {0.f, 0.f, 0.f, 0.f};
#pragma unroll
                for (int ks = 0; ks < 8; ++ks) { const i32x4 b_ = *(const LAS i32x4*)(uadr[ks & 3] + rp + 256 * (ks >> 2));
                    const i32x8 b8_ = {b_.x, b_.y, b_.z, b_.w, 0, 0, 0, 0};
                    const i32x8 a8_ = {hA[ks].x, hA[ks].y, hA[ks].z, hA[ks].w, 0, 0, 0, 0};
                    acc = __builtin_amdgcn_mfma_scale_f32_16x16x128_f8f6f4(a8_, b8_, acc, 4  , 4  , 0, 127, 0, 127); }
                dotA = (tt == grp) ? acc[0] : dotA; dotB = (tt == grp + 4) ? acc[0] : dotB;
                __builtin_amdgcn_sched_barrier(0);
                if (tt + PEER_URT < 8) { PEER_ISSUE8U(tt + PEER_URT); PEER_LOADIDX((tt + PEER_URT + 1) & 7); }
                __builtin_amdgcn_sched_barrier(0);
            }
            const float ascale = 1.0f / (PEER_H4_SCALE * PEER_UF4_SCALE);
            unsigned loA, hiA, loB, hiB; float bscA, bscB;
            { const float av = dotA * ascale, bv = dotB * ascale;
              const float cA = sgate[lane] * (0.5f * av * (1.0f + erff(av * 0.70710678118654752f))), cB = sgate[64 + lane] * (0.5f * bv * (1.0f + erff(bv * 0.70710678118654752f)));
              const float mxA = __builtin_bit_cast(float, row_max16(__builtin_bit_cast(unsigned, fabsf(cA)))), mxB = __builtin_bit_cast(float, row_max16(__builtin_bit_cast(unsigned, fabsf(cB))));
              const float qsA = mxA > 0.f ? 7.0f * __builtin_amdgcn_rcpf(mxA) : 0.f, qsB = mxB > 0.f ? 7.0f * __builtin_amdgcn_rcpf(mxB) : 0.f;
              const unsigned cqA = ((unsigned)(int)__builtin_rintf(cA * qsA) & 15u) << (4 * (lane & 7)), cqB = ((unsigned)(int)__builtin_rintf(cB * qsB) & 15u) << (4 * (lane & 7));
              loA = (lane & 8) ? 0u : cqA; hiA = (lane & 8) ? cqA : 0u; loB = (lane & 8) ? 0u : cqB; hiB = (lane & 8) ? cqB : 0u;
              loA |= dpp_u<0xB1>(loA); loA |= dpp_u<0x4E>(loA); loA |= dpp_u<0x141>(loA); loA |= dpp_u<0x140>(loA);
              hiA |= dpp_u<0xB1>(hiA); hiA |= dpp_u<0x4E>(hiA); hiA |= dpp_u<0x141>(hiA); hiA |= dpp_u<0x140>(hiA);
              loB |= dpp_u<0xB1>(loB); loB |= dpp_u<0x4E>(loB); loB |= dpp_u<0x141>(loB); loB |= dpp_u<0x140>(loB);
              hiB |= dpp_u<0xB1>(hiB); hiB |= dpp_u<0x4E>(hiB); hiB |= dpp_u<0x141>(hiB); hiB |= dpp_u<0x140>(hiB);
              bscA = mxA * (1.0f / 7.0f); bscB = mxB * (1.0f / 7.0f); }
            unsigned* rec = (unsigned*)(F.ws + WS_PL) + t * PEER_REC_WORDS;
            rec[lane] = (unsigned)sidx[lane]; rec[64 + lane] = (unsigned)sidx[64 + lane];
            if ((lane & 15) == 0) { rec[128 + grp] = loA; rec[132 + grp] = loB; rec[136 + grp] = hiA; rec[140 + grp] = hiB; rec[144 + grp] = __builtin_bit_cast(unsigned, bscA); rec[148 + grp] = __builtin_bit_cast(unsigned, bscB); }
            asm volatile("s_waitcnt lgkmcnt(0)" ::: "memory");
            if (lane == 0) flags[slot] = 0u;
        }
#undef PEER_ALOAD
#undef PEER_ISSUE8U
    }
}

DI void peer_v_phase(Frame& F, int tg, bool dry) {
    F.refresh();
    __syncthreads();
    const int lane = F.lane, wv = F.wave;
    LAS unsigned char* wb = F.lds + wv * PEER_VW_BYTES;
    LAS int* sidx = (LAS int*)wb;
    LAS unsigned char* ring = wb + 512; const unsigned ringb = (unsigned)(uintptr_t)ring;
    const unsigned char* Vb = F.ws + WS_V;
    const int a16 = (lane ^ 16) << 2, a32 = (lane ^ 32) << 2;
    unsigned usw[4];
#pragma unroll
    for (int q = 0; q < 4; ++q) usw[q] = 16u * (unsigned)((lane & 31) ^ (2 * q + (lane >> 5))) + (4096u - 1024u * q);
#define PEER_ISSUE8V(tile) do { const unsigned rs_ = (unsigned)__builtin_amdgcn_readfirstlane((int)(ringb + (unsigned)((tile) & 1) * 8192u)); \
        glds16s_x4(Vb - 4096, nx[0] + usw[0], nx[1] + usw[1], nx[2] + usw[2], nx[3] + usw[3], rs_); \
        glds16s_x4(Vb - 4096, nx[4] + (usw[0] ^ 128u), nx[5] + (usw[1] ^ 128u), nx[6] + (usw[2] ^ 128u), nx[7] + (usw[3] ^ 128u), rs_ + 4096u); } while (0)
    unsigned vxo[8];
#pragma unroll
    for (int l = 0; l < 8; ++l) vxo[l] = 32u * (unsigned)(l ^ ((lane & 15) >> 1));
    const LAS unsigned char* rowb0 = ring + (lane & 15) * 512 + 16 * (((lane >> 5) ^ lane) & 1) + 8 * ((lane >> 4) & 1);
    float gf[16];
#pragma unroll
    for (int cb = 0; cb < 16; ++cb) gf[cb] = F.final_norm_g[lane + 64 * cb];
    const int TSTEP = PEER_VACT * F.G;
    if (wv >= PEER_VACT) return;
    unsigned pi0 = 0u, pi1 = 0u, pcw = 0u; float px[16];
#define PEER_VFETCH(tl_) do { const size_t t_ = (size_t)tg * TG + (tl_); const unsigned* rec_ = (const unsigned*)(F.ws + WS_PL) + t_ * PEER_REC_WORDS; pi0 = rec_[lane]; pi1 = rec_[64 + lane]; pcw = rec_[128 + (lane & 31)]; \
        const float* xo_ = F.out + t_ * 1024 + lane; _Pragma("unroll") for (int cb = 0; cb < 16; ++cb) px[cb] = xo_[64 * cb]; } while (0)
    { const int tl0 = F.vcu + F.G * wv; if (tl0 < TG) PEER_VFETCH(tl0); else {
#pragma unroll
        for (int cb = 0; cb < 16; ++cb) px[cb] = 0.f; } }
#pragma unroll 1
    for (int tl = F.vcu + F.G * wv; tl < TG; tl += TSTEP) {
        const size_t t = (size_t)tg * TG + tl;
        const unsigned cw = pcw; float xa[16];
#pragma unroll
        for (int cb = 0; cb < 16; ++cb) xa[cb] = px[cb];
        sidx[lane] = (int)(dry ? pi0 & PROBE_VMASK : pi0); sidx[64 + lane] = (int)(dry ? pi1 & PROBE_VMASK : pi1);
        asm volatile("s_waitcnt lgkmcnt(0)" ::: "memory");
        unsigned nx[8];
        PEER_LOADIDX(0); PEER_ISSUE8V(0); PEER_LOADIDX(1); PEER_ISSUE8V(1); PEER_LOADIDX(2);
        float oacc[16];
#pragma unroll
        for (int cb = 0; cb < 16; ++cb) oacc[cb] = 0.f;
#pragma unroll 1
        for (int vb = 0; vb < 8; ++vb) {
            if (vb < 6) asm volatile("s_waitcnt vmcnt(8)" ::: "memory"); else if (vb == 6) asm volatile("s_waitcnt vmcnt(27)" ::: "memory"); else asm volatile("s_waitcnt vmcnt(19)" ::: "memory");
            const int clo = __builtin_amdgcn_readlane((int)cw, vb), chi = __builtin_amdgcn_readlane((int)cw, 8 + vb);
            const float bsc = __builtin_bit_cast(float, __builtin_amdgcn_readlane((int)cw, 16 + vb));
            const LAS unsigned char* rowp = rowb0 + (vb & 1) * 8192;
#pragma unroll
            for (int cb = 0; cb < 16; ++cb) {
                const i32x2 tr = __builtin_amdgcn_ds_read_tr4_b64_v2i32((LAS i32x2*)(rowp + vxo[cb & 7] + 256 * (cb >> 3)));
                const int ai = __builtin_amdgcn_sdot8(chi, tr.y, __builtin_amdgcn_sdot8(clo, tr.x, 0, false), false);
                oacc[cb] += (float)ai * bsc;
            }
            if (vb < 6) { PEER_ISSUE8V(vb + 2); PEER_LOADIDX((vb + 3) & 7); }
            if (vb == 5) { const int tn_ = tl + TSTEP < TG ? tl + TSTEP : tl; PEER_VFETCH(tn_); }
        }
        float* xo = dry ? (float*)(F.ws + WS_PROJ + (128u << 20)) + (size_t)tl * 1024 + lane : F.out + t * 1024 + lane;
        float ss = 0.f;
#pragma unroll
        for (int cb = 0; cb < 16; ++cb) { xa[cb] = xa[cb] + oacc[cb] * (1.0f / PEER_U_SCALE); ss += xa[cb] * xa[cb]; }
        ss = row_sum16(ss); ss += bperm_f(a16, ss); ss += bperm_f(a32, ss);
        const float rf = __builtin_amdgcn_rsqf(ss * (1.0f / 1024.0f) + EPS);
#pragma unroll
        for (int cb = 0; cb < 16; ++cb) xo[64 * cb] = xa[cb] * rf * gf[cb];
    }
#undef PEER_VFETCH
#undef PEER_ISSUE8V
}
#undef PEER_LOADIDX

DI void convert_uv(Frame& F, int part, int nparts, int cu, int ncu) {
    F.refresh();
    const int gt = cu * 512 + F.tid, NGT = ncu * 512, per = (2 * 16384 * 64) / nparts;
    for (int id = part * per + gt; id < (part + 1) * per; id += NGT) {
        const int which = id >> 20, off = (id & ((1 << 20) - 1)) * 16;
        const float* src = (which ? F.peer_v : F.peer_u) + off; unsigned char* dst = F.ws + (which ? WS_V : WS_U) + off / 2;
        u32x2 o;
        if (which == 0) {
#pragma unroll
            for (int q = 0; q < 2; ++q) { const f32x4 v0 = *(const f32x4*)(src + 8 * q) * PEER_UF4_SCALE, v1 = *(const f32x4*)(src + 8 * q + 4) * PEER_UF4_SCALE;
                unsigned pk = __builtin_amdgcn_cvt_scalef32_pk_fp4_f32(0u, v0.x, v0.y, 1.0f, 0); pk = __builtin_amdgcn_cvt_scalef32_pk_fp4_f32(pk, v0.z, v0.w, 1.0f, 1);
                pk = __builtin_amdgcn_cvt_scalef32_pk_fp4_f32(pk, v1.x, v1.y, 1.0f, 2); pk = __builtin_amdgcn_cvt_scalef32_pk_fp4_f32(pk, v1.z, v1.w, 1.0f, 3); o[q] = pk; }
        } else {
#pragma unroll
            for (int q = 0; q < 2; ++q) { const f32x4 v0 = *(const f32x4*)(src + 8 * q) * PEER_U_SCALE, v1 = *(const f32x4*)(src + 8 * q + 4) * PEER_U_SCALE; unsigned pk = 0u;
#pragma unroll
                for (int k = 0; k < 4; ++k) { pk |= ((unsigned)(int)__builtin_rintf(fminf(fmaxf(v0[k], -7.f), 7.f)) & 15u) << (4 * k); pk |= ((unsigned)(int)__builtin_rintf(fminf(fmaxf(v1[k], -7.f), 7.f)) & 15u) << (16 + 4 * k); }
                o[q] = pk; }
        }
        *(u32x2*)dst = o;
    }
}

constexpr int N_PHASES = 21;
struct Args { const float* in[17]; float* out; unsigned char* ws; int ph_lo, ph_hi; };

__global__ void __launch_bounds__(NWAVES * 64, 2) fwd_kernel(Args args) {
    extern __shared__ __attribute__((aligned(16))) unsigned char lds_raw[];
    Frame F;
    F.lds = (LAS unsigned char*)lds_raw;
    F.tid = threadIdx.x; F.lane = F.tid & 63; F.wave = __builtin_amdgcn_readfirstlane(F.tid >> 6);
    F.G = gridDim.x; { const int bx = blockIdx.x; F.vcu = (F.G % 8 == 0) ? (bx % 8) * (F.G / 8) + bx / 8 : bx; }
    F.x = args.in[0]; F.mem = args.in[1]; F.norm_mix_g = args.in[2]; F.w_in = args.in[3]; F.hg_lb = args.in[4]; F.hg_norm_g = args.in[5]; F.sc_conv_w = args.in[6];
    F.mem_norm_g = args.in[7]; F.w_mem_kv = args.in[8]; F.w_branch = args.in[9]; F.w_out = args.in[10]; F.norm_ffn_g = args.in[11]; F.peer_w_q = args.in[12];
    F.peer_sub_keys = args.in[13]; F.peer_u = args.in[14]; F.peer_v = args.in[15]; F.final_norm_g = args.in[16];
    F.out = args.out; F.ws = args.ws;
    volatile LAS unsigned* MISC = (volatile LAS unsigned*)(F.lds + MISC_OFF);
    for (int u = F.tid; u < (LDS_BYTES - MISC_OFF) / 4; u += NWAVES * 64) MISC[u] = 0u;
    __syncthreads();
    unsigned* barw = (unsigned*)(F.ws + WS_CTL) + CW_BAR;
    XcdBarrier bar; bar.bar = barw; bar.x = 0; bar.st = nullptr;
    const bool one_launch = (args.ph_hi - args.ph_lo) > 1;
    if (one_launch) bar = xcd_barrier_post(barw, MISC + 8);
    const int lo = args.ph_lo, hi = args.ph_hi;
#define IN(k) (lo <= (k) && (k) < hi)
#ifndef PMASK
#define PMASK 0x3ff
#endif
#define PC_(c) ((PMASK >> (c)) & 1)
#ifndef REP_MASK
#define REP_MASK 0
#endif
#define REPS(c) for (int rep_ = 0; rep_ < 1 + 2 * ((REP_MASK >> (c)) & 1); ++rep_)
#define SEAM(k) do { if (IN(k) && IN((k) + 1)) xcd_barrier(bar); } while (0)
    unsigned char* ws = F.ws;
    const int G = F.G, cid = (int)blockIdx.x;

    if (PC_(0) && IN(0)) { REPS(0) p0_prologue(F); } SEAM(0);

#pragma unroll 1
    for (int g = 0; g < NGRP; ++g) {
        const int pb = 1 + 6 * g;
        if (PC_(1) && IN(pb)) REPS(1) {
            pg8::InOrder S; S.init(TG, PC, G, cid); S.H = (const char*)(ws + WS_XG) + (size_t)g * TG * 1024 * 2; S.Win = (const char*)(ws + WS_WIN); S.Mn = (const char*)(ws + WS_MN); S.Wkv = (const char*)(ws + WS_WKV); S.n_extra = (g == 0) ? 64 : 0;
            pg8::EpiIn E{(bf16*)(ws + WS_PROJ), (bf16*)(ws + WS_KMEM), (bf16*)(ws + WS_VT)};
            pg8::gemm_phase<pg8::EpiIn, pg8::InOrder, true, true>(F.lds, pg8::Gemm{1024, 1024, 1024}, S, E);
            if (cid >= 128) convert_uv(F, g, NGRP, cid - 128, G - 128);
        } SEAM(pb);
        if (PC_(2) && IN(pb + 1)) REPS(2) {
            for (int it = F.vcu * 4; it < BG * 4 * NCHUNK; it += G * 4) { for (int k = 0; k < 4; ++k) hgrn_a_item(F, it + k, k < 3); }
            for (int it = F.vcu; it < BG * 4 * 8; it += G) attn_item(F, g, it);
            conv_phase(F);
        } SEAM(pb + 1);
        if (PC_(3) && IN(pb + 2)) { REPS(3) hgrn_scan(F); } SEAM(pb + 2);
        if (PC_(4) && IN(pb + 3)) REPS(4) { for (int it = F.vcu * 4; it < BG * 4 * NCHUNK; it += G * 4) { for (int k = 0; k < 4; ++k) hgrn_c_item(F, it + k, k < 3); } } SEAM(pb + 3);
        if (PC_(5) && IN(pb + 4)) REPS(5) {
            pg8::BranchOrder S; S.init(TG, 1024, G, cid); S.Y = (const char*)(ws + WS_YHG); S.Wb = (const char*)(ws + WS_WBR);
            pg8::EpiBranch E{(const bf16*)(ws + WS_PROJ), (bf16*)(ws + WS_MACC), (bf16*)(ws + WS_MERGED)};
            pg8::gemm_phase<pg8::EpiBranch, pg8::BranchOrder, true, true>(F.lds, pg8::Gemm{512, 512, 512}, S, E);
        } SEAM(pb + 4);
        if (PC_(6) && IN(pb + 5)) REPS(6) {
            pg8::PlainOrder S; S.init(TG, 1024, G, cid); S.A = (const char*)(ws + WS_MERGED); S.Bt = (const char*)(ws + WS_WOUT); S.a_tile = 256 * 1024 * 2; S.b_tile = 256 * 1024 * 2;
            pg8::EpiOut E{F.x + (size_t)g * TG * 1024, F.out + (size_t)g * TG * 1024, (bf16*)(ws + WS_XG) + (size_t)g * TG * 1024, F.norm_ffn_g, (float*)(ws + WS_SSP) + (size_t)g * TG * 16};
            pg8::gemm_phase<pg8::EpiOut, pg8::PlainOrder, true, true>(F.lds, pg8::Gemm{1024, 1024, 1024}, S, E);
        } SEAM(pb + 5);
    }
#pragma unroll 1
    for (int tg = 0; tg < NGRP; ++tg) {
        const int pb = 13 + 4 * tg;
        if (PC_(7) && IN(pb)) REPS(7) {
            pg8::PlainOrder S; S.init(TG, 2048, G, cid); S.A = (const char*)(ws + WS_XG) + (size_t)tg * TG * 1024 * 2; S.Bt = (const char*)(ws + WS_WQ); S.a_tile = 256 * 1024 * 2; S.b_tile = 256 * 1024 * 2;
            pg8::EpiQ E{(bf16*)(ws + WS_Q), 2048, (const float*)(ws + WS_SSP) + (size_t)tg * TG * 16};
            pg8::gemm_phase<pg8::EpiQ, pg8::PlainOrder, true, true>(F.lds, pg8::Gemm{1024, 1024, 1024}, S, E);
        } SEAM(pb);
        if (PC_(8) && IN(pb + 1)) REPS(8) {
            pg8::ScoreOrder S; S.init(TG, 2048, G, cid); S.Q = (const char*)(ws + WS_Q); S.Kbd = (const char*)(ws + WS_KBD);
            pg8::EpiF32 E{(float*)(ws + WS_S), 2048};
            pg8::gemm_phase<pg8::EpiF32, pg8::ScoreOrder, true, true>(F.lds, pg8::Gemm{2048, 256, 256}, S, E);
        } SEAM(pb + 1);
        if (PC_(9) && IN(pb + 2)) { REPS(9) peer_u_phase(F, tg); } SEAM(pb + 2);
        if (PC_(9) && IN(pb + 3)) { REPS(10) peer_v_phase(F, tg, rep_ < 2 * ((REP_MASK >> 10) & 1)); } SEAM(pb + 3);
    }
#undef IN
#undef SEAM
}

extern "C" void kernel_launch(void* const* d_in, const int* in_sizes, int n_in, void* d_out, int out_size, void* d_ws, size_t ws_size, hipStream_t stream) {
    static int ready = 0;
    if (ready == 0) {
        if (n_in != 17 || out_size != T_ALL * D_MODEL || ws_size < WS_END) { fprintf(stderr, "kernel_launch: unexpected shapes (n_in %d, out %d, ws %zu)\n", n_in, out_size, ws_size); ready = -1; return; }
        if (hipFuncSetAttribute((const void*)fwd_kernel, hipFuncAttributeMaxDynamicSharedMemorySize, LDS_BYTES) != hipSuccess) { fprintf(stderr, "kernel_launch: hipFuncSetAttribute failed\n"); ready = -1; return; }
        ready = 1;
    }
    if (ready < 0) return;
    (void)hipMemsetAsync((char*)d_ws + WS_CTL, 0, CTL_ZERO_BYTES, stream);
    Args a{};
    for (int i = 0; i < 17; ++i) a.in[i] = (const float*)d_in[i];
    a.out = (float*)d_out; a.ws = (unsigned char*)d_ws;
    const int grid = 256;
#if MK_N_LAUNCHES == 1
    a.ph_lo = 0; a.ph_hi = N_PHASES;
    hipLaunchKernelGGL(fwd_kernel, dim3(grid), dim3(NWAVES * 64), LDS_BYTES, stream, a);
#else
    for (int li = 0; li < N_PHASES; ++li) { a.ph_lo = li; a.ph_hi = li + 1; hipLaunchKernelGGL(fwd_kernel, dim3(grid), dim3(NWAVES * 64), LDS_BYTES, stream, a); }
#endif
}
```

Baseline: 2.064 ms.

## Overlap phases with split-arrive barriers and fuse branch accumulation into registers

After: 1.796 ms. 1.15x faster.

```diff
diff --git a/kernel.hip b/kernel.hip
--- a/kernel.hip
+++ b/kernel.hip
@@ -43,9 +43,11 @@
 constexpr size_t WS_MERGED = 224 * MiB;
 constexpr size_t WS_PROJ = 256 * MiB;
 constexpr size_t WS_U = 496 * MiB, WS_V = 504 * MiB;
-constexpr size_t WS_Q = 176 * MiB;
+constexpr size_t WS_Q = 160 * MiB;
 constexpr size_t WS_S = 256 * MiB;
-constexpr size_t WS_PL = 448 * MiB;
+constexpr size_t WS_S1 = 384 * MiB;
+constexpr int S1_SPLIT = 14336;
+constexpr size_t WS_PL = 128 * MiB;
 constexpr size_t WS_END = 512 * MiB;
 constexpr size_t OUT_SST = 64 * MiB;
 
@@ -74,7 +76,7 @@
 DI float sigmoidf_(float z) { return 1.0f / (1.0f + __expf(-z)); }
 
 namespace pg8 {
-constexpr int BM = 256, BK = 64, HALF = 128, HTB = HALF * BK * 2, STAGE_BYTES = 8 * HTB, NXCD = 8, WGM = 8;
+constexpr int BM = 256, BK = 64, HALF = 128, HTB = HALF * BK * 2, STAGE_BYTES = 8 * HTB, NXCD = 8, WGM = 2;
 __host__ __device__ __forceinline__ int lds_byte(int r, int c) { const int st = (r >> 4) * 2 + (c >> 5), rr = r & 15, cc = c & 31, ob = rr * 64 + cc * 2; return st * 1024 + (ob ^ (((ob >> 9) & 1) << 5)); }
 __host__ __device__ __forceinline__ void stage_rc(int b, int& R, int& C) { const int st = b / 1024, sb = b % 1024, swz = sb ^ (((sb >> 9) & 1) << 5); R = (st >> 1) * 16 + swz / 64; C = (st & 1) * 32 + (swz % 64) / 2; }
 __host__ __device__ __forceinline__ int perm32(int rho) { const int n = rho >> 4, i = rho & 15; return 8 * (i >> 2) + 4 * n + (i & 3); }
@@ -83,6 +85,7 @@
 struct Gemm { int lda, ldb, K; };
 
 struct StaticOrder {
+    static constexpr bool KEEP_ACC = false;
     int nM, nN, nwg, G, c;
     __device__ void init(int M, int N, int G_, int c_) { nM = M / BM; nN = N / BM; nwg = nM * nN; G = G_; c = c_; }
     __device__ bool tile(int i, Unit& u) const {
@@ -186,6 +189,7 @@
         if constexpr (ALIGN_EPI) { if (wr == 0) PG8_BAR; }
         E(acc, cur, wr, wc, fr, fq);
         if (!has_next) break;
+        if (!(Sched::KEEP_ACC && nxt.z != 0)) {
 #pragma unroll
         for (int a = 0; a < 2; ++a)
 #pragma unroll
@@ -194,6 +198,7 @@
                 for (int m = 0; m < 4; ++m)
 #pragma unroll
                     for (int n = 0; n < 2; ++n) acc[a][b][m][n] = (f32x4){0.f, 0.f, 0.f, 0.f};
+        }
         cur = nxt; cA = nA; cB = nB; ++ui;
         if constexpr (ALIGN_EPI) { if (wr == 1) PG8_BAR; }
     }
@@ -236,6 +241,7 @@
     DI const char* a_base(const Unit& u) const { const long d1 = Mn - H, d2 = (Wkv + (size_t)512 * 1024 * 2) - H; return H + ((u.z == 1) ? d1 : 0L) + ((u.z == 2) ? d2 : 0L) + (size_t)u.pm * (256 * 1024 * 2); }
     DI const char* b_base(const Unit& u) const { const long d1 = Wkv - Win, d2 = Mn - Win; return Win + ((u.z == 1) ? d1 : 0L) + ((u.z == 2) ? d2 : 0L) + (size_t)u.pn * (256 * 1024 * 2); }
 };
+DI void st16_wt(void* p, u32x4 v) { asm volatile("global_store_dwordx4 %0, %1, off sc1 nt\n\ts_nop 1" :: "v"(p), "v"(v) : "memory"); }
 struct EpiIn {
     static constexpr bool PERM = true;
     bf16* proj; bf16* kmem; bf16* vt;
@@ -249,10 +255,11 @@
 #pragma unroll
                 for (int bj = 0; bj < 2; ++bj) { const f32x4 v0 = acc[ai][bj][m][0], v1 = acc[ai][bj][m][1];
                     u32x4 w; w.x = cvt_pk_bf16(v0[0], v0[1]); w.y = cvt_pk_bf16(v0[2], v0[3]); w.z = cvt_pk_bf16(v1[0], v1[1]); w.w = cvt_pk_bf16(v1[2], v1[3]);
-                    *(u32x4*)(rowp + bj * HALF) = w; } }
+                    st16_wt(rowp + bj * HALF, w); } }
     }
 };
 struct BranchOrder : StaticOrder {
+    static constexpr bool KEEP_ACC = true;
     const char* Y; const char* Wb;
     __device__ bool next(int i, Unit& u) const { if (!tile(i / 3, u)) return false; u.z = i % 3; return true; }
     DI const char* a_base(const Unit& u) const { return Y + (size_t)u.z * (16 * MiB) + (size_t)u.pm * (256 * 512 * 2); }
@@ -282,16 +289,14 @@
 };
 struct EpiQ {
     static constexpr bool PERM = true;
-    bf16* O; int ldc; const float* ssp;
+    bf16* O; int ldc; const LAS float* rsl;
     DI void operator()(const f32x4 (&acc)[2][2][4][2], const Unit& u, int wr, int wc, int fr, int fq) const {
-        const int row0 = u.pm * BM + wr * 64 + fr, col0 = u.pn * BM + wc * 32 + 8 * fq;
+        const int lr0 = wr * 64 + fr, row0 = u.pm * BM + lr0, col0 = u.pn * BM + wc * 32 + 8 * fq;
 #pragma unroll
         for (int ai = 0; ai < 2; ++ai)
 #pragma unroll
-            for (int m = 0; m < 4; ++m) { const int row = row0 + ai * HALF + m * 16; const f32x4* sp = (const f32x4*)(ssp + (size_t)row * 16);
-                const f32x4 s0 = sp[0], s1 = sp[1], s2 = sp[2], s3 = sp[3];
-                const float ss = ((s0[0] + s0[1]) + (s0[2] + s0[3])) + ((s1[0] + s1[1]) + (s1[2] + s1[3])) + ((s2[0] + s2[1]) + (s2[2] + s2[3])) + ((s3[0] + s3[1]) + (s3[2] + s3[3]));
-                const float rs = 1.0f / sqrtf(ss * (1.0f / 1024.0f) + EPS);
+            for (int m = 0; m < 4; ++m) { const int row = row0 + ai * HALF + m * 16;
+                const float rs = rsl[u.z * 256 + lr0 + ai * HALF + m * 16];
                 bf16* rowp = O + (size_t)row * ldc + col0;
 #pragma unroll
                 for (int bj = 0; bj < 2; ++bj) { const f32x4 v0 = acc[ai][bj][m][0] * rs, v1 = acc[ai][bj][m][1] * rs;
@@ -302,13 +307,14 @@
 };
 struct EpiF32 {
     static constexpr bool PERM = false;
-    float* C; int ldc;
+    float* C; int ldc; int hi_pm; long hi_delta;
     DI void operator()(const f32x4 (&acc)[2][2][4][2], const Unit& u, int wr, int wc, int fr, int fq) const {
         const int row0 = u.pm * BM + wr * 64 + fr, col0 = u.pn * BM + wc * 32 + 4 * fq;
+        float* Cb = C + (u.pm >= hi_pm ? hi_delta : 0L);
 #pragma unroll
         for (int ai = 0; ai < 2; ++ai)
 #pragma unroll
-            for (int m = 0; m < 4; ++m) { float* rowp = C + (size_t)(row0 + ai * HALF + m * 16) * ldc + col0;
+            for (int m = 0; m < 4; ++m) { float* rowp = Cb + (size_t)(row0 + ai * HALF + m * 16) * ldc + col0;
 #pragma unroll
                 for (int bj = 0; bj < 2; ++bj)
 #pragma unroll
@@ -317,25 +323,29 @@
 };
 struct EpiBranch {
     static constexpr bool PERM = true;
-    const bf16* proj; bf16* gbuf; bf16* merged;
-    DI void operator()(const f32x4 (&acc)[2][2][4][2], const Unit& u, int wr, int wc, int fr, int fq) const {
+    const bf16* proj; bf16* merged;
+    DI void operator()(f32x4 (&acc)[2][2][4][2], const Unit& u, int wr, int wc, int fr, int fq) const {
         const int row0 = u.pm * BM + wr * 64 + fr, col0 = u.pn * BM + wc * 32 + 8 * fq;
+        const int gz = u.z * 1024, gn = (u.z < 2 ? u.z + 1 : u.z) * 1024;
 #pragma unroll
         for (int ai = 0; ai < 2; ++ai)
 #pragma unroll
             for (int m = 0; m < 4; ++m) { const int row = row0 + ai * HALF + m * 16;
 #pragma unroll
                 for (int bj = 0; bj < 2; ++bj) { const int col = col0 + bj * HALF;
-                    const u32x4 gw = *(const u32x4*)(proj + (size_t)row * PC + C_GATE + u.z * 1024 + col);
+                    const bf16* gp = proj + (size_t)row * PC + C_GATE + col;
+                    const u32x4 gw = *(const u32x4*)(gp + gz), gx = *(const u32x4*)(gp + gn);
                     f32x4 v0 = acc[ai][bj][m][0], v1 = acc[ai][bj][m][1];
-                    v0[0] *= fast_sig(bflo(gw.x)); v0[1] *= fast_sig(bfhi(gw.x)); v0[2] *= fast_sig(bflo(gw.y)); v0[3] *= fast_sig(bfhi(gw.y));
-                    v1[0] *= fast_sig(bflo(gw.z)); v1[1] *= fast_sig(bfhi(gw.z)); v1[2] *= fast_sig(bflo(gw.w)); v1[3] *= fast_sig(bfhi(gw.w));
-                    const size_t off = (size_t)row * 1024 + col;
-                    if (u.z == 2) { const u32x4 p0 = *(const u32x4*)(gbuf + off), p1 = *(const u32x4*)(gbuf + (size_t)TG * 1024 + off);
-                        v0[0] += bflo(p0.x) + bflo(p1.x); v0[1] += bfhi(p0.x) + bfhi(p1.x); v0[2] += bflo(p0.y) + bflo(p1.y); v0[3] += bfhi(p0.y) + bfhi(p1.y);
-                        v1[0] += bflo(p0.z) + bflo(p1.z); v1[1] += bfhi(p0.z) + bfhi(p1.z); v1[2] += bflo(p0.w) + bflo(p1.w); v1[3] += bfhi(p0.w) + bfhi(p1.w); }
-                    u32x4 w; w.x = cvt_pk_bf16(v0[0], v0[1]); w.y = cvt_pk_bf16(v0[2], v0[3]); w.z = cvt_pk_bf16(v1[0], v1[1]); w.w = cvt_pk_bf16(v1[2], v1[3]);
-                    *(u32x4*)((u.z == 2 ? merged : gbuf + (size_t)u.z * TG * 1024) + off) = w; }
+                    float r[8];
+#pragma unroll
+                    for (int k = 0; k < 4; ++k) {
+                        const float d0 = 1.0f + __builtin_amdgcn_exp2f(-1.4426950408889634f * bflo(gw[k])), d1 = 1.0f + __builtin_amdgcn_exp2f(-1.4426950408889634f * bfhi(gw[k]));
+                        const float n0 = u.z < 2 ? 1.0f + __builtin_amdgcn_exp2f(-1.4426950408889634f * bflo(gx[k])) : 1.0f, n1 = u.z < 2 ? 1.0f + __builtin_amdgcn_exp2f(-1.4426950408889634f * bfhi(gx[k])) : 1.0f;
+                        r[2 * k] = n0 * __builtin_amdgcn_rcpf(d0); r[2 * k + 1] = n1 * __builtin_amdgcn_rcpf(d1); }
+                    v0[0] *= r[0]; v0[1] *= r[1]; v0[2] *= r[2]; v0[3] *= r[3]; v1[0] *= r[4]; v1[1] *= r[5]; v1[2] *= r[6]; v1[3] *= r[7];
+                    if (u.z == 2) { u32x4 w; w.x = cvt_pk_bf16(v0[0], v0[1]); w.y = cvt_pk_bf16(v0[2], v0[3]); w.z = cvt_pk_bf16(v1[0], v1[1]); w.w = cvt_pk_bf16(v1[2], v1[3]);
+                        *(u32x4*)(merged + (size_t)row * 1024 + col) = w; }
+                    else { acc[ai][bj][m][0] = v0; acc[ai][bj][m][1] = v1; } }
                 asm volatile("" ::: "memory"); }
     }
 };
@@ -354,7 +364,7 @@
 #pragma unroll
                 for (int bj = 0; bj < 2; ++bj) { const size_t off = (size_t)row * 1024 + col0 + bj * HALF;
                     const f32x4 v0 = acc[ai][bj][m][0] + *(const f32x4*)(x + off), v1 = acc[ai][bj][m][1] + *(const f32x4*)(x + off + 4);
-                    *(f32x4*)(x1 + off) = v0; *(f32x4*)(x1 + off + 4) = v1;
+                    __builtin_nontemporal_store(v0, (f32x4*)(x1 + off)); __builtin_nontemporal_store(v1, (f32x4*)(x1 + off + 4));
                     ss += (v0[0] * v0[0] + v0[1] * v0[1]) + (v0[2] * v0[2] + v0[3] * v0[3]) + (v1[0] * v1[0] + v1[1] * v1[1]) + (v1[2] * v1[2] + v1[3] * v1[3]);
                     const f32x4 a = v0 * g0[bj], b = v1 * g1[bj];
                     u32x4 w; w.x = cvt_pk_bf16(a[0], a[1]); w.y = cvt_pk_bf16(a[2], a[3]); w.z = cvt_pk_bf16(b[0], b[1]); w.w = cvt_pk_bf16(b[2], b[3]);
@@ -364,6 +374,27 @@
                 asm volatile("" ::: "memory"); }
     }
 };
+struct QOrder : PlainOrder { int lo = 0, hi = 1 << 30;
+    __device__ bool next(int i, Unit& u) const { i += lo; if (i >= hi || !tile(i, u)) return false; u.z = i; return true; } };
+template <class Y> struct MixOrder {
+    static constexpr bool KEEP_ACC = false;
+    Y y; PlainOrder o; int ny, no, ins;
+    __device__ void finish(int c) { Unit t; ny = 0; while (y.next(ny, t)) ++ny; no = 0; while (o.next(no, t)) ++no; ins = ny; (void)c; }
+    __device__ bool next(int i, Unit& u) const {
+        if (i >= ny + no) return false;
+        if (i >= ins && i < ins + no) { (void)o.next(i - ins, u); u.z = 3; } else { (void)y.next(i < ins ? i : i - no, u); }
+        return true;
+    }
+    DI const char* a_base(const Unit& u) const { const char* p = y.a_base(u); const long d = o.a_base(u) - p; return p + ((u.z == 3) ? d : 0L); }
+    DI const char* b_base(const Unit& u) const { const char* p = y.b_base(u); const long d = o.b_base(u) - p; return p + ((u.z == 3) ? d : 0L); }
+};
+template <class EY> struct EpiMix {
+    static constexpr bool PERM = true;
+    EY ey; EpiOut eo;
+    DI void operator()(const f32x4 (&acc)[2][2][4][2], const Unit& u, int wr, int wc, int fr, int fq) const { if (u.z == 3) eo(acc, u, wr, wc, fr, fq); else ey(acc, u, wr, wc, fr, fq); }
+};
+static_assert(EpiIn::PERM && EpiOut::PERM, "mixed streams need one weight staging order");
+
 }
 
 #define XB_TMO      128
@@ -418,15 +449,48 @@
             const unsigned og = xb_add(&bar[XB_TOP], 1u);
             const unsigned tg = og / nx;
             if (og + 1u == (tg + 1u) * nx) xb_add(&bar[XB_TOPGEN], 1u);
-            else XB_SPIN(xb_ld(&bar[XB_TOPGEN]) == tg, bar);
+            else XB_SPIN((int)(xb_ld(&bar[XB_TOPGEN]) - tg) <= 0, bar);
             __builtin_amdgcn_fence(__ATOMIC_ACQUIRE, "agent");
             xb_add(&bar[XB_XGEN(b.x)], 1u);
             asm volatile("s_waitcnt vmcnt(0)" ::: "memory");
         } else {
-            XB_SPIN(xb_ld(&bar[XB_XGEN(b.x)]) == gen, bar);
+            XB_SPIN((int)(xb_ld(&bar[XB_XGEN(b.x)]) - gen) <= 0, bar);
             __builtin_amdgcn_fence(__ATOMIC_ACQUIRE, "agent");
             asm volatile("s_waitcnt vmcnt(0)" ::: "memory");
         }
+    }
+    __syncthreads();
+}
+
+DI void xcd_barrier_arrive(const XcdBarrier& b) {
+    asm volatile("s_waitcnt vmcnt(0)" ::: "memory");
+    __syncthreads();
+    if (threadIdx.x == 0) {
+        unsigned* bar = b.bar;
+        __builtin_amdgcn_s_waitcnt(0);
+        unsigned nloc = b.st[0], nx = b.st[1];
+        if (nloc == 0u) { xcd_barrier_complete(bar, b.x, nloc, nx); b.st[0] = nloc; b.st[1] = nx; }
+        const unsigned old = xb_add(&bar[XB_XSUB(b.x)], 1u);
+        const unsigned gen = old / nloc;
+        unsigned last = 0u;
+        if (old + 1u == (gen + 1u) * nloc) {
+            __builtin_amdgcn_fence(__ATOMIC_RELEASE, "agent");
+            asm volatile("s_waitcnt vmcnt(0)" ::: "memory");
+            const unsigned og = xb_add(&bar[XB_TOP], 1u);
+            if (og + 1u == (og / nx + 1u) * nx) xb_add(&bar[XB_TOPGEN], 1u);
+            last = 1u;
+        }
+        b.st[2] = last; b.st[3] = gen;
+    }
+}
+DI void xcd_barrier_wait(const XcdBarrier& b) {
+    if (threadIdx.x == 0) {
+        unsigned* bar = b.bar;
+        const unsigned last = b.st[2], gen = b.st[3];
+        XB_SPIN((int)(xb_ld(&bar[XB_TOPGEN]) - gen) <= 0, bar);
+        __builtin_amdgcn_fence(__ATOMIC_ACQUIRE, "agent");
+        if (last) xb_add(&bar[XB_XGEN(b.x)], 1u);
+        asm volatile("s_waitcnt vmcnt(0)" ::: "memory");
     }
     __syncthreads();
 }
@@ -452,7 +516,7 @@
         *(u32x4*)(WT + (size_t)(n0 + n) * K + k0 + 8 * c) = o; }
     asm volatile("s_waitcnt lgkmcnt(0)" ::: "memory");
 }
-DI void rms_row_to_bf16(const float* xrow, const float* g, bf16* orow, int lane) {
+DI void rms_row_to_bf16(const float* xrow, const float* g, bf16* orow, int lane, bool stream = false) {
     const f32x4* xr = (const f32x4*)xrow + lane; const f32x4* gr = (const f32x4*)g + lane;
     f32x4 v[4]; float s = 0.f;
 #pragma unroll
@@ -461,7 +525,8 @@
     unsigned long long* o8 = (unsigned long long*)orow + lane;
 #pragma unroll
     for (int j = 0; j < 4; ++j) { const f32x4 gg = gr[64 * j]; const f32x4 y = v[j] * rstd * gg;
-        o8[64 * j] = (unsigned long long)pk2(y.x, y.y) | ((unsigned long long)pk2(y.z, y.w) << 32); }
+        const unsigned long long w = (unsigned long long)pk2(y.x, y.y) | ((unsigned long long)pk2(y.z, y.w) << 32);
+        if (stream) __builtin_nontemporal_store(w, o8 + 64 * j); else o8[64 * j] = w; }
 }
 DI void p0_prologue(Frame& F) {
     F.refresh();
@@ -489,7 +554,8 @@
     for (int it = gt; it < 1024; it += NGT) { const float a0 = F.hg_lb[it], a1 = F.hg_lb[1024 + it]; const float m = fmaxf(a0, a1); const float e0 = __expf(a0 - m), e1 = __expf(a1 - m);
         ((float*)(ws + WS_LB))[it] = e0 / (e0 + e1); }
     for (int m = gw; m < BATCH * NMEM; m += NGW) rms_row_to_bf16(F.mem + (size_t)m * 1024, F.mem_norm_g, (bf16*)(ws + WS_MN) + (size_t)m * 1024, F.lane);
-    for (int m = gw; m < T_ALL; m += NGW) rms_row_to_bf16(F.x + (size_t)m * 1024, F.norm_mix_g, (bf16*)(ws + WS_XG) + (size_t)m * 1024, F.lane);
+    for (int m0 = gw; m0 < T_ALL; m0 += NGW) { const int m = m0 < TG ? m0 + TG : m0 - TG;
+        rms_row_to_bf16(F.x + (size_t)m * 1024, F.norm_mix_g, (bf16*)(ws + WS_XG) + (size_t)m * 1024, F.lane, m >= TG); }
 }
 
 DI s16x4 tr16(const LAS unsigned char* p) { return __builtin_bit_cast(s16x4, __builtin_amdgcn_ds_read_tr16_b64_v4i16((LAS v4i16_t*)p)); }
@@ -505,7 +571,7 @@
 DI void stage_tile(LAS unsigned char* tile, const bf16* src, int tid) {
 #pragma unroll
     for (int i = 0; i < 2; ++i) { const int id = tid + 512 * i, c = id >> 4, ch = id & 15;
-        *(LAS u32x4*)(tile + c * TS + ch * 16) = *(const u32x4*)(src + (size_t)c * PC + ch * 8); }
+        *(LAS u32x4*)(tile + c * TS + ch * 16) = __builtin_nontemporal_load((const u32x4*)(src + (size_t)c * PC + ch * 8)); }
 }
 DI float touch_tile(const bf16* src, int i128) { return *(const float*)(src + (size_t)(i128 >> 1) * PC + (i128 & 1) * 64); }
 DI void gate8(const LAS unsigned char* zt, int dp, int ts, f32x2 lb, f32x2 (&L)[8], f32x2 (&kk)[8], f32x2 (&lf)[8]) {
@@ -588,9 +654,9 @@
 #pragma unroll 4
         for (int s = 0; s < 32; ++s) { const int n = dir ? 31 - s : s, item = bh * 32 + n;
             const size_t off = ((size_t)(item * 2 + dir) * 128 + e) * 128 + d4 * 4;
-            u32x2 o; o.x = cvtpk(S.x, S.y); o.y = cvtpk(S.z, S.w); *(u32x2*)(Sst + off) = o;
+            u32x2 o; o.x = cvtpk(S.x, S.y); o.y = cvtpk(S.z, S.w); __builtin_nontemporal_store(o, (u32x2*)(Sst + off));
             const f32x4 dc = *(const f32x4*)(dec + (size_t)(item * 2 + dir) * 128 + d4 * 4);
-            const u32x2 wv = *(const u32x2*)(dS + off);
+            const u32x2 wv = __builtin_nontemporal_load((const u32x2*)(dS + off));
             S.x = dc.x * S.x + bflo(wv.x); S.y = dc.y * S.y + bfhi(wv.x); S.z = dc.z * S.z + bflo(wv.y); S.w = dc.w * S.w + bfhi(wv.y); }
     }
 }
@@ -794,11 +860,11 @@
 DI void peer_topk_first(const float* srow, LAS float* ssc, LAS unsigned char* six, int lane) {
     const int gq = lane >> 4, li = lane & 15;
     const float* sl = srow + (gq >> 1) * 256 + (gq & 1) * 128 + li * 8;
-    f32x4 nva = *(const f32x4*)sl, nvb = *(const f32x4*)(sl + 4);
+    f32x4 nva = __builtin_nontemporal_load((const f32x4*)sl), nvb = __builtin_nontemporal_load((const f32x4*)(sl + 4));
 #pragma unroll 1
     for (int hp = 0; hp < 4; ++hp) {
         const f32x4 va = nva, vb = nvb;
-        if (hp < 3) { nva = *(const f32x4*)(sl + 512 * (hp + 1)); nvb = *(const f32x4*)(sl + 512 * (hp + 1) + 4); }
+        if (hp < 3) { nva = __builtin_nontemporal_load((const f32x4*)(sl + 512 * (hp + 1))); nvb = __builtin_nontemporal_load((const f32x4*)(sl + 512 * (hp + 1) + 4)); }
         unsigned k[8];
         k[0] = ord_key(va.x, li * 8 + 0); k[1] = ord_key(va.y, li * 8 + 1); k[2] = ord_key(va.z, li * 8 + 2); k[3] = ord_key(va.w, li * 8 + 3);
         k[4] = ord_key(vb.x, li * 8 + 4); k[5] = ord_key(vb.y, li * 8 + 5); k[6] = ord_key(vb.z, li * 8 + 6); k[7] = ord_key(vb.w, li * 8 + 7);
@@ -876,8 +942,12 @@
 #define PEER_LOADIDX(tile) do { const LAS int* ip_ = sidx + 16 * (tile) + (lane >> 5); _Pragma("unroll") for (int j_ = 0; j_ < 8; ++j_) nx[j_] = (unsigned)ip_[2 * j_]; } while (0)
 
 constexpr int PEER_URT = 4;
-constexpr int PEER_USLOT_OFF = 0, PEER_UFLAG_OFF = 8192, PEER_ULIST_OFF = 8256, PEER_UHROW_OFF = 13376, PEER_URING_OFF = 15616, PEER_URING_BYTES = PEER_URT * 8192;
-static_assert(PEER_ULIST_OFF + 4 * 1280 <= PEER_UHROW_OFF && PEER_UHROW_OFF + 4 * 512 <= PEER_URING_OFF && PEER_URING_OFF % 256 == 0 && PEER_URING_OFF + 4 * PEER_URING_BYTES <= MISC_OFF, "PEER U-phase LDS map");
+#ifndef PEER_USPLIT
+#define PEER_USPLIT 1
+#endif
+constexpr int PEER_USLOT_BYTES = 1280;
+constexpr int PEER_USLOT_OFF = 0, PEER_UFLAG_OFF = 8 * PEER_USLOT_BYTES, PEER_ULIST_OFF = PEER_UFLAG_OFF + 64, PEER_UHROW_OFF = PEER_ULIST_OFF + 4 * 1280, PEER_URING_OFF = 17664, PEER_URING_BYTES = PEER_URT * 8192;
+static_assert(PEER_UHROW_OFF + 4 * 512 <= PEER_URING_OFF && PEER_URING_OFF % 256 == 0 && PEER_URING_OFF + 4 * PEER_URING_BYTES <= MISC_OFF, "PEER U-phase LDS map");
 DI void peer_u_phase(Frame& F, int tg) {
     F.refresh();
     __syncthreads();
@@ -891,14 +961,20 @@
         int k = 0;
 #pragma unroll 1
         for (int tl = F.vcu + F.G * pr; tl < TG; tl += TSTEP, ++k) {
-            const float* srow = (const float*)(F.ws + WS_S) + (size_t)tl * 2048;
+            const float* srow = (const float*)(F.ws + (tg == 0 ? WS_S : (tl < S1_SPLIT ? WS_S1 : (size_t)0))) + (size_t)tl * 2048;
             float tch0 = 0.f;
             if (tl + TSTEP < TG) tch0 = (srow + (size_t)TSTEP * 2048)[lane * 32];
-            peer_topk_first(srow, ssc, six, lane);
             const int slot = 2 * pr + (k & 1);
-            while (flags[slot] != 0u) __builtin_amdgcn_s_sleep(2);
-            asm volatile("" ::: "memory");
-            peer_topk_second(ssc, six, (LAS int*)(F.lds + PEER_USLOT_OFF + slot * 1024), (LAS float*)(F.lds + PEER_USLOT_OFF + slot * 1024 + 512), lane, 16383, 0, 8);
+            if (PEER_USPLIT) {
+                while (flags[slot] != 0u) __builtin_amdgcn_s_sleep(2);
+                asm volatile("" ::: "memory");
+                peer_topk_first(srow, (LAS float*)(F.lds + PEER_USLOT_OFF + slot * PEER_USLOT_BYTES), F.lds + PEER_USLOT_OFF + slot * PEER_USLOT_BYTES + 1024, lane);
+            } else {
+                peer_topk_first(srow, ssc, six, lane);
+                while (flags[slot] != 0u) __builtin_amdgcn_s_sleep(2);
+                asm volatile("" ::: "memory");
+                peer_topk_second(ssc, six, (LAS int*)(F.lds + PEER_USLOT_OFF + slot * PEER_USLOT_BYTES), (LAS float*)(F.lds + PEER_USLOT_OFF + slot * PEER_USLOT_BYTES + 512), lane, 16383, 0, 8);
+            }
             asm volatile("s_waitcnt lgkmcnt(0)" :: "v"(tch0) : "memory");
             if (lane == 0) flags[slot] = 1u;
         }
@@ -936,9 +1012,14 @@
             for (int ks = 0; ks < 8; ++ks) hA[ks] = *(const LAS i32x4*)(hrow + 64 * ks + 16 * grp);
             if (tl + TSTEP < TG) PEER_ALOAD(tl + TSTEP);
             const int slot = 2 * pr + (k & 1);
-            const LAS int* sidx = (const LAS int*)(F.lds + PEER_USLOT_OFF + slot * 1024); const LAS float* sgate = (const LAS float*)(F.lds + PEER_USLOT_OFF + slot * 1024 + 512);
+            const LAS unsigned char* sb = F.lds + PEER_USLOT_OFF + slot * PEER_USLOT_BYTES;
+            LAS int* pidx = (LAS int*)(F.lds + PEER_ULIST_OFF + pr * 1280); LAS float* pgate = (LAS float*)(F.lds + PEER_ULIST_OFF + pr * 1280 + 512);
+            const LAS int* sidx = PEER_USPLIT ? (const LAS int*)pidx : (const LAS int*)sb; const LAS float* sgate = PEER_USPLIT ? (const LAS float*)pgate : (const LAS float*)(sb + 512);
             while (flags[slot] != 1u) __builtin_amdgcn_s_sleep(2);
             asm volatile("" ::: "memory");
+            if (PEER_USPLIT) { peer_topk_second((const LAS float*)sb, sb + 1024, pidx, pgate, lane, 16383, 0, 8);
+                asm volatile("s_waitcnt lgkmcnt(0)" ::: "memory");
+                if (lane == 0) flags[slot] = 0u; }
             unsigned nx[8];
 #pragma unroll
             for (int tt = 0; tt < PEER_URT; ++tt) { PEER_LOADIDX(tt); PEER_ISSUE8U(tt); }
@@ -975,8 +1056,7 @@
             unsigned* rec = (unsigned*)(F.ws + WS_PL) + t * PEER_REC_WORDS;
             rec[lane] = (unsigned)sidx[lane]; rec[64 + lane] = (unsigned)sidx[64 + lane];
             if ((lane & 15) == 0) { rec[128 + grp] = loA; rec[132 + grp] = loB; rec[136 + grp] = hiA; rec[140 + grp] = hiB; rec[144 + grp] = __builtin_bit_cast(unsigned, bscA); rec[148 + grp] = __builtin_bit_cast(unsigned, bscB); }
-            asm volatile("s_waitcnt lgkmcnt(0)" ::: "memory");
-            if (lane == 0) flags[slot] = 0u;
+            if (!PEER_USPLIT) { asm volatile("s_waitcnt lgkmcnt(0)" ::: "memory"); if (lane == 0) flags[slot] = 0u; }
         }
 #undef PEER_ALOAD
 #undef PEER_ISSUE8U
@@ -1048,37 +1128,61 @@
         ss = row_sum16(ss); ss += bperm_f(a16, ss); ss += bperm_f(a32, ss);
         const float rf = __builtin_amdgcn_rsqf(ss * (1.0f / 1024.0f) + EPS);
 #pragma unroll
-        for (int cb = 0; cb < 16; ++cb) xo[64 * cb] = xa[cb] * rf * gf[cb];
+        for (int cb = 0; cb < 16; ++cb) __builtin_nontemporal_store(xa[cb] * rf * gf[cb], xo + 64 * cb);
     }
 #undef PEER_VFETCH
 #undef PEER_ISSUE8V
 }
 #undef PEER_LOADIDX
 
-DI void convert_uv(Frame& F, int part, int nparts, int cu, int ncu) {
+constexpr int UV_IDS = 2 * 16384 * 64;
+DI void convert_uv(Frame& F, int begin, int end, int cu, int ncu) {
     F.refresh();
-    const int gt = cu * 512 + F.tid, NGT = ncu * 512, per = (2 * 16384 * 64) / nparts;
-    for (int id = part * per + gt; id < (part + 1) * per; id += NGT) {
-        const int which = id >> 20, off = (id & ((1 << 20) - 1)) * 16;
-        const float* src = (which ? F.peer_v : F.peer_u) + off; unsigned char* dst = F.ws + (which ? WS_V : WS_U) + off / 2;
-        u32x2 o;
-        if (which == 0) {
-#pragma unroll
-            for (int q = 0; q < 2; ++q) { const f32x4 v0 = *(const f32x4*)(src + 8 * q) * PEER_UF4_SCALE, v1 = *(const f32x4*)(src + 8 * q + 4) * PEER_UF4_SCALE;
-                unsigned pk = __builtin_amdgcn_cvt_scalef32_pk_fp4_f32(0u, v0.x, v0.y, 1.0f, 0); pk = __builtin_amdgcn_cvt_scalef32_pk_fp4_f32(pk, v0.z, v0.w, 1.0f, 1);
-                pk = __builtin_amdgcn_cvt_scalef32_pk_fp4_f32(pk, v1.x, v1.y, 1.0f, 2); pk = __builtin_amdgcn_cvt_scalef32_pk_fp4_f32(pk, v1.z, v1.w, 1.0f, 3); o[q] = pk; }
-        } else {
-#pragma unroll
-            for (int q = 0; q < 2; ++q) { const f32x4 v0 = *(const f32x4*)(src + 8 * q) * PEER_U_SCALE, v1 = *(const f32x4*)(src + 8 * q + 4) * PEER_U_SCALE; unsigned pk = 0u;
-#pragma unroll
-                for (int k = 0; k < 4; ++k) { pk |= ((unsigned)(int)__builtin_rintf(fminf(fmaxf(v0[k], -7.f), 7.f)) & 15u) << (4 * k); pk |= ((unsigned)(int)__builtin_rintf(fminf(fmaxf(v1[k], -7.f), 7.f)) & 15u) << (16 + 4 * k); }
-                o[q] = pk; }
-        }
-        *(u32x2*)dst = o;
-    }
-}
-
-constexpr int N_PHASES = 21;
+    const int gt = cu * 512 + F.tid, NGT = ncu * 512;
+#pragma unroll 1
+    for (int id0 = begin + gt; id0 < end; id0 += 4 * NGT) {
+        f32x4 v[4][4];
+#pragma unroll
+        for (int k = 0; k < 4; ++k) { const int id = id0 + k * NGT < end ? id0 + k * NGT : id0; const int which = id >> 20, off = (id & ((1 << 20) - 1)) * 16; const float* src = (which ? F.peer_v : F.peer_u) + off;
+#pragma unroll
+            for (int j = 0; j < 4; ++j) v[k][j] = *(const f32x4*)(src + 4 * j); }
+#pragma unroll
+        for (int k = 0; k < 4; ++k) { const int id = id0 + k * NGT; if (id >= end) break;
+            const int which = id >> 20, off = (id & ((1 << 20) - 1)) * 16; unsigned char* dst = F.ws + (which ? WS_V : WS_U) + off / 2;
+            u32x2 o;
+            if (which == 0) {
+#pragma unroll
+                for (int q = 0; q < 2; ++q) { const f32x4 v0 = v[k][2 * q] * PEER_UF4_SCALE, v1 = v[k][2 * q + 1] * PEER_UF4_SCALE;
+                    unsigned pk = __builtin_amdgcn_cvt_scalef32_pk_fp4_f32(0u, v0.x, v0.y, 1.0f, 0); pk = __builtin_amdgcn_cvt_scalef32_pk_fp4_f32(pk, v0.z, v0.w, 1.0f, 1);
+                    pk = __builtin_amdgcn_cvt_scalef32_pk_fp4_f32(pk, v1.x, v1.y, 1.0f, 2); pk = __builtin_amdgcn_cvt_scalef32_pk_fp4_f32(pk, v1.z, v1.w, 1.0f, 3); o[q] = pk; }
+            } else {
+#pragma unroll
+                for (int q = 0; q < 2; ++q) { const f32x4 v0 = v[k][2 * q] * PEER_U_SCALE, v1 = v[k][2 * q + 1] * PEER_U_SCALE; unsigned pk = 0u;
+#pragma unroll
+                    for (int e = 0; e < 4; ++e) { pk |= ((unsigned)(int)__builtin_rintf(fminf(fmaxf(v0[e], -7.f), 7.f)) & 15u) << (4 * e); pk |= ((unsigned)(int)__builtin_rintf(fminf(fmaxf(v1[e], -7.f), 7.f)) & 15u) << (16 + 4 * e); }
+                    o[q] = pk; }
+            }
+            __builtin_nontemporal_store(o, (u32x2*)dst); }
+    }
+}
+
+constexpr int QRS_OFF = 131072, QRS_MAXU = 3;
+static_assert(QRS_OFF + QRS_MAXU * 1024 <= MISC_OFF, "q row scales in LDS");
+template <class QS> DI void q_row_scales(Frame& F, const QS& S, int tg) {
+    F.refresh();
+    const float* ssp = (const float*)(F.ws + WS_SSP) + (size_t)tg * TG * 16;
+    LAS float* rsl = (LAS float*)(F.lds + QRS_OFF);
+    pg8::Unit u;
+    for (int i = 0; i < QRS_MAXU && S.next(i, u); ++i) {
+        if (F.tid < 256) { const f32x4* sp = (const f32x4*)(ssp + (size_t)(u.pm * 256 + F.tid) * 16);
+            const f32x4 s0 = sp[0], s1 = sp[1], s2 = sp[2], s3 = sp[3];
+            const float ss = ((s0[0] + s0[1]) + (s0[2] + s0[3])) + ((s1[0] + s1[1]) + (s1[2] + s1[3])) + ((s2[0] + s2[1]) + (s2[2] + s2[3])) + ((s3[0] + s3[1]) + (s3[2] + s3[3]));
+            rsl[u.z * 256 + F.tid] = 1.0f / sqrtf(ss * (1.0f / 1024.0f) + EPS); }
+    }
+    __syncthreads();
+}
+
+constexpr int N_PHASES = 19;
 struct Args { const float* in[17]; float* out; unsigned char* ws; int ph_lo, ph_hi; };
 
 __global__ void __launch_bounds__(NWAVES * 64, 2) fwd_kernel(Args args) {
@@ -1109,20 +1213,50 @@
 #endif
 #define REPS(c) for (int rep_ = 0; rep_ < 1 + 2 * ((REP_MASK >> (c)) & 1); ++rep_)
 #define SEAM(k) do { if (IN(k) && IN((k) + 1)) xcd_barrier(bar); } while (0)
+#define LOCAL_SEAM(k) do { if (IN(k) && IN((k) + 1)) { asm volatile("s_waitcnt vmcnt(0)" ::: "memory"); __builtin_amdgcn_fence(__ATOMIC_RELEASE, "workgroup"); __syncthreads(); __builtin_amdgcn_fence(__ATOMIC_ACQUIRE, "workgroup"); } } while (0)
     unsigned char* ws = F.ws;
     const int G = F.G, cid = (int)blockIdx.x;
 
-    if (PC_(0) && IN(0)) { REPS(0) p0_prologue(F); } SEAM(0);
-
+    constexpr int UV_T1 = 699392, UV_T2 = 2 * 699392;
+    if (PC_(0) && IN(0)) { REPS(0) p0_prologue(F); }
+    if (one_launch && IN(0) && IN(2)) { xcd_barrier_arrive(bar); convert_uv(F, 0, UV_T1, cid, G); xcd_barrier_wait(bar); }
+    else SEAM(0);
+
+    auto opq = [](int v) { asm volatile("" : "+s"(v)); return v; };
+    auto mk_in = [&](int g) { pg8::InOrder S; S.init(TG, PC, opq(G), opq(cid)); S.H = (const char*)(ws + WS_XG) + (size_t)g * TG * 1024 * 2; S.Win = (const char*)(ws + WS_WIN); S.Mn = (const char*)(ws + WS_MN); S.Wkv = (const char*)(ws + WS_WKV); S.n_extra = (g == 0) ? 64 : 0; return S; };
+    auto mk_out = [&]() { pg8::PlainOrder S; S.init(TG, 1024, opq(G), opq(cid)); S.A = (const char*)(ws + WS_MERGED); S.Bt = (const char*)(ws + WS_WOUT); S.a_tile = 256 * 1024 * 2; S.b_tile = 256 * 1024 * 2; return S; };
+    auto mk_q = [&](int tg) { pg8::QOrder S; S.init(TG, 2048, opq(G), opq(cid)); S.A = (const char*)(ws + WS_XG) + (size_t)tg * TG * 1024 * 2; S.Bt = (const char*)(ws + WS_WQ); S.a_tile = 256 * 1024 * 2; S.b_tile = 256 * 1024 * 2; return S; };
+    auto ep_out = [&](int g) { return pg8::EpiOut{F.x + (size_t)g * TG * 1024, F.out + (size_t)g * TG * 1024, (bf16*)(ws + WS_XG) + (size_t)g * TG * 1024, F.norm_ffn_g, (float*)(ws + WS_SSP) + (size_t)g * TG * 16}; };
+    auto ep_q = [&](int) { return pg8::EpiQ{(bf16*)(ws + WS_Q), 2048, (const LAS float*)(F.lds + QRS_OFF)}; };
+    const pg8::EpiIn ep_in{(bf16*)(ws + WS_PROJ), (bf16*)(ws + WS_KMEM), (bf16*)(ws + WS_VT)};
+    auto do_q = [&](int tg, int lo_, int hi_) __attribute__((always_inline)) { pg8::QOrder S = mk_q(tg); S.lo = lo_; S.hi = hi_; q_row_scales(F, S, tg); const pg8::EpiQ E = ep_q(tg);
+        pg8::gemm_phase<pg8::EpiQ, pg8::QOrder, true, true>(F.lds, pg8::Gemm{1024, 1024, 1024}, S, E); };
 #pragma unroll 1
     for (int g = 0; g < NGRP; ++g) {
-        const int pb = 1 + 6 * g;
-        if (PC_(1) && IN(pb)) REPS(1) {
-            pg8::InOrder S; S.init(TG, PC, G, cid); S.H = (const char*)(ws + WS_XG) + (size_t)g * TG * 1024 * 2; S.Win = (const char*)(ws + WS_WIN); S.Mn = (const char*)(ws + WS_MN); S.Wkv = (const char*)(ws + WS_WKV); S.n_extra = (g == 0) ? 64 : 0;
-            pg8::EpiIn E{(bf16*)(ws + WS_PROJ), (bf16*)(ws + WS_KMEM), (bf16*)(ws + WS_VT)};
-            pg8::gemm_phase<pg8::EpiIn, pg8::InOrder, true, true>(F.lds, pg8::Gemm{1024, 1024, 1024}, S, E);
-            if (cid >= 128) convert_uv(F, g, NGRP, cid - 128, G - 128);
-        } SEAM(pb);
+        const int pb = g == 0 ? 1 : 6;
+        if (PC_(1) && IN(pb)) {
+            if (g == 0) { REPS(1) { const pg8::InOrder S = mk_in(0);
+                pg8::gemm_phase<pg8::EpiIn, pg8::InOrder, true, true>(F.lds, pg8::Gemm{1024, 1024, 1024}, S, ep_in); } }
+            else { pg8::MixOrder<pg8::InOrder> S; S.y = mk_in(1); S.o = mk_out(); S.finish(opq(cid));
+                const pg8::EpiMix<pg8::EpiIn> E{ep_in, ep_out(0)};
+                pg8::gemm_phase<pg8::EpiMix<pg8::EpiIn>, pg8::MixOrder<pg8::InOrder>, true, true>(F.lds, pg8::Gemm{1024, 1024, 1024}, S, E); }
+            if (!(one_launch && IN(pb + 1)) && cid >= 128) convert_uv(F, g * (UV_IDS / 2), (g + 1) * (UV_IDS / 2), cid - 128, G - 128);
+        }
+        if (one_launch && IN(pb) && IN(pb + 1)) { xcd_barrier_arrive(bar); convert_uv(F, g == 0 ? UV_T1 : UV_T2, g == 0 ? UV_T2 : UV_IDS, cid, G); xcd_barrier_wait(bar); }
+        else SEAM(pb);
+        if (one_launch && IN(pb + 1) && IN(pb + 3)) {
+            if (PC_(2)) { for (int it = F.vcu * 4; it < BG * 4 * NCHUNK; it += G * 4) { for (int k = 0; k < 4; ++k) hgrn_a_item(F, it + k, k < 3); } }
+            xcd_barrier_arrive(bar);
+            if (PC_(2)) conv_phase(F);
+            xcd_barrier_wait(bar);
+            if (PC_(3)) hgrn_scan(F);
+            xcd_barrier_arrive(bar);
+            if (PC_(2)) { for (int it = F.vcu; it < BG * 4 * 8; it += G) attn_item(F, g, it); }
+            xcd_barrier_wait(bar);
+            if (PC_(4)) { for (int it = F.vcu * 4; it < BG * 4 * NCHUNK; it += G * 4) { for (int k = 0; k < 4; ++k) hgrn_c_item(F, it + k, k < 3); } }
+            if (g == NGRP - 1 && IN(11)) { xcd_barrier_arrive(bar); if (PC_(6)) do_q(0, 0, 1); xcd_barrier_wait(bar); }
+            else xcd_barrier(bar);
+        } else {
         if (PC_(2) && IN(pb + 1)) REPS(2) {
             for (int it = F.vcu * 4; it < BG * 4 * NCHUNK; it += G * 4) { for (int k = 0; k < 4; ++k) hgrn_a_item(F, it + k, k < 3); }
             for (int it = F.vcu; it < BG * 4 * 8; it += G) attn_item(F, g, it);
@@ -1130,35 +1264,43 @@
         } SEAM(pb + 1);
         if (PC_(3) && IN(pb + 2)) { REPS(3) hgrn_scan(F); } SEAM(pb + 2);
         if (PC_(4) && IN(pb + 3)) REPS(4) { for (int it = F.vcu * 4; it < BG * 4 * NCHUNK; it += G * 4) { for (int k = 0; k < 4; ++k) hgrn_c_item(F, it + k, k < 3); } } SEAM(pb + 3);
+        }
         if (PC_(5) && IN(pb + 4)) REPS(5) {
             pg8::BranchOrder S; S.init(TG, 1024, G, cid); S.Y = (const char*)(ws + WS_YHG); S.Wb = (const char*)(ws + WS_WBR);
-            pg8::EpiBranch E{(const bf16*)(ws + WS_PROJ), (bf16*)(ws + WS_MACC), (bf16*)(ws + WS_MERGED)};
+            pg8::EpiBranch E{(const bf16*)(ws + WS_PROJ), (bf16*)(ws + WS_MERGED)};
             pg8::gemm_phase<pg8::EpiBranch, pg8::BranchOrder, true, true>(F.lds, pg8::Gemm{512, 512, 512}, S, E);
-        } SEAM(pb + 4);
-        if (PC_(6) && IN(pb + 5)) REPS(6) {
-            pg8::PlainOrder S; S.init(TG, 1024, G, cid); S.A = (const char*)(ws + WS_MERGED); S.Bt = (const char*)(ws + WS_WOUT); S.a_tile = 256 * 1024 * 2; S.b_tile = 256 * 1024 * 2;
-            pg8::EpiOut E{F.x + (size_t)g * TG * 1024, F.out + (size_t)g * TG * 1024, (bf16*)(ws + WS_XG) + (size_t)g * TG * 1024, F.norm_ffn_g, (float*)(ws + WS_SSP) + (size_t)g * TG * 16};
-            pg8::gemm_phase<pg8::EpiOut, pg8::PlainOrder, true, true>(F.lds, pg8::Gemm{1024, 1024, 1024}, S, E);
-        } SEAM(pb + 5);
-    }
-#pragma unroll 1
-    for (int tg = 0; tg < NGRP; ++tg) {
-        const int pb = 13 + 4 * tg;
-        if (PC_(7) && IN(pb)) REPS(7) {
-            pg8::PlainOrder S; S.init(TG, 2048, G, cid); S.A = (const char*)(ws + WS_XG) + (size_t)tg * TG * 1024 * 2; S.Bt = (const char*)(ws + WS_WQ); S.a_tile = 256 * 1024 * 2; S.b_tile = 256 * 1024 * 2;
-            pg8::EpiQ E{(bf16*)(ws + WS_Q), 2048, (const float*)(ws + WS_SSP) + (size_t)tg * TG * 16};
-            pg8::gemm_phase<pg8::EpiQ, pg8::PlainOrder, true, true>(F.lds, pg8::Gemm{1024, 1024, 1024}, S, E);
-        } SEAM(pb);
-        if (PC_(8) && IN(pb + 1)) REPS(8) {
-            pg8::ScoreOrder S; S.init(TG, 2048, G, cid); S.Q = (const char*)(ws + WS_Q); S.Kbd = (const char*)(ws + WS_KBD);
-            pg8::EpiF32 E{(float*)(ws + WS_S), 2048};
-            pg8::gemm_phase<pg8::EpiF32, pg8::ScoreOrder, true, true>(F.lds, pg8::Gemm{2048, 256, 256}, S, E);
-        } SEAM(pb + 1);
-        if (PC_(9) && IN(pb + 2)) { REPS(9) peer_u_phase(F, tg); } SEAM(pb + 2);
-        if (PC_(9) && IN(pb + 3)) { REPS(10) peer_v_phase(F, tg, rep_ < 2 * ((REP_MASK >> 10) & 1)); } SEAM(pb + 3);
-    }
+        } if (!(one_launch && g == NGRP - 1 && IN(pb + 5))) SEAM(pb + 4);
+    }
+    const bool fuseq = one_launch && IN(10) && IN(11), fuse2 = one_launch && IN(11) && IN(17);
+    if (IN(11)) {
+        if (fuseq) xcd_barrier_arrive(bar);
+        if (PC_(6)) do_q(0, fuseq ? 1 : 0, 1 << 30);
+        if (fuseq) xcd_barrier_wait(bar);
+        if (PC_(6)) { const pg8::PlainOrder S = mk_out(); const pg8::EpiOut E = ep_out(1);
+            pg8::gemm_phase<pg8::EpiOut, pg8::PlainOrder, true, true>(F.lds, pg8::Gemm{1024, 1024, 1024}, S, E); }
+        if (fuse2) xcd_barrier_arrive(bar);
+    } LOCAL_SEAM(11);
+    auto do_q1 = [&]() __attribute__((always_inline)) { if (PC_(7)) REPS(7) do_q(1, 0, 1 << 30); };
+    auto do_score = [&](int tg) __attribute__((always_inline)) { if (PC_(8)) REPS(8) {
+        pg8::ScoreOrder S; S.init(TG, 2048, opq(G), opq(cid)); S.Q = (const char*)(ws + WS_Q); S.Kbd = (const char*)(ws + WS_KBD);
+        pg8::EpiF32 E{(float*)(ws + (tg == 0 ? WS_S : WS_S1)), 2048, tg == 0 ? (1 << 30) : S1_SPLIT / 256, -(long)(WS_S1 / 4)};
+        pg8::gemm_phase<pg8::EpiF32, pg8::ScoreOrder, true, true>(F.lds, pg8::Gemm{2048, 256, 256}, S, E); } };
+#define LOCAL_SYNC() do { asm volatile("s_waitcnt vmcnt(0)" ::: "memory"); __builtin_amdgcn_fence(__ATOMIC_RELEASE, "workgroup"); __syncthreads(); __builtin_amdgcn_fence(__ATOMIC_ACQUIRE, "workgroup"); } while (0)
+    if (IN(12)) do_score(0);
+    if (fuse2) { xcd_barrier_wait(bar);
+                 xcd_barrier_arrive(bar); do_q1(); LOCAL_SYNC(); do_score(1); xcd_barrier_wait(bar);
+                 xcd_barrier_arrive(bar); }
+    else SEAM(12);
+    if (PC_(9) && IN(13)) { REPS(9) peer_u_phase(F, 0); } LOCAL_SEAM(13);
+    if (PC_(9) && IN(14)) { REPS(10) peer_v_phase(F, 0, rep_ < 2 * ((REP_MASK >> 10) & 1)); }
+    if (fuse2) xcd_barrier_wait(bar);
+    else { LOCAL_SEAM(14); if (IN(15)) do_q1(); LOCAL_SEAM(15); if (IN(16)) do_score(1); SEAM(16); }
+    if (PC_(9) && IN(17)) { REPS(9) peer_u_phase(F, 1); } LOCAL_SEAM(17);
+    if (PC_(9) && IN(18)) { REPS(10) peer_v_phase(F, 1, rep_ < 2 * ((REP_MASK >> 10) & 1)); }
+#undef LOCAL_SYNC
 #undef IN
 #undef SEAM
+#undef LOCAL_SEAM
 }
 
 extern "C" void kernel_launch(void* const* d_in, const int* in_sizes, int n_in, void* d_out, int out_size, void* d_ws, size_t ws_size, hipStream_t stream) {
```
